# Kernel optimization log

Hardware: AMD Instinct MI355X
Metric: run time of the kernel (lower is better)

Reference implementation:

```python
"""One inference step of a hybrid diffusion / flow-matching backbone (DEPTH layers, shared weights).

Group (i)  context pass : x_prompt (BATCH, SEQ, D_MODEL) context tokens, modulated by c_ctx (D_MODEL,),
                          reading only context tokens in every mixer.
Group (ii) denoising    : x_sample (DEC_BATCH, DEC_SEQ, D_MODEL) latent tokens on a flattened grid of width GRID_W,
                          conditioning c (DEC_BATCH, D_MODEL), cached context tensors for PAST_LEN context tokens.

Each layer: adaLN(SiLU(cond)) -> [RMSNorm, modulate] -> one combined input projection partitioned among
  A: grouped-query attention (q/k RMSNorm, 2-D axial rotary on latent tokens),
  B: multi-head latent attention (low-rank q and kv, decoupled 2-D rotary key),
  C: bidirectional order-2 Hyena long convolution (FFT),
  plus per-branch sigmoid gate columns; branches projected to D_MODEL, gate-merged, one output projection,
  gated residual; then [RMSNorm, modulate] -> ConvFFN (up, centred depthwise conv width 3, SiLU gate, down),
  gated residual. Final RMSNorm.

Cache / state inputs (leading dim DEC_BATCH):
  cache_gqa_k   (DEC_BATCH, DEPTH, PAST_LEN, GQA_KV_HEADS, HEAD_DIM)  normalised context keys of mixer A
  cache_gqa_v   (DEC_BATCH, DEPTH, PAST_LEN, GQA_KV_HEADS, HEAD_DIM)  context values of mixer A
  cache_mla_ckv (DEC_BATCH, DEPTH, PAST_LEN, MLA_KV_RANK)             normalised compressed kv latent of mixer B
  cache_mla_kpe (DEC_BATCH, DEPTH, PAST_LEN, MLA_ROPE)                decoupled rotary key of mixer B (no rotation)

Returns (y_prompt, y_sample, new_gqa_k, new_gqa_v, new_mla_ckv, new_mla_kpe):
  y_prompt    (BATCH, SEQ, D_MODEL)
  y_sample    (DEC_BATCH, DEC_SEQ, D_MODEL)
  new_gqa_k   (BATCH, DEPTH, SEQ, GQA_KV_HEADS, HEAD_DIM)
  new_gqa_v   (BATCH, DEPTH, SEQ, GQA_KV_HEADS, HEAD_DIM)
  new_mla_ckv (BATCH, DEPTH, SEQ, MLA_KV_RANK)
  new_mla_kpe (BATCH, DEPTH, SEQ, MLA_ROPE)
"""
import math
import jax, jax.numpy as jnp
from jax import lax

D_MODEL = 1024
BATCH = 16
SEQ = 256
DEPTH = 2
DEC_BATCH = 4
DEC_SEQ = 2048
PAST_LEN = 256

GRID_W = 64
HEAD_DIM = 64
GQA_Q_HEADS = 8
GQA_KV_HEADS = 2
MLA_HEADS = 8
MLA_Q_RANK = 384
MLA_KV_RANK = 256
MLA_NOPE = 64
MLA_ROPE = 32
MLA_V = 64
HY_CH = 512
HY_ORDER = 2
HY_BANDS = 8
HY_EMB = 1 + 2 * HY_BANDS
HY_FFN = 64
HY_TARGET = 1e-2
HY_FAST_DECAY_PCT = 0.3
HY_SLOW_DECAY_PCT = 1.5
N_BRANCH = 3
BRANCH_W = 512
FFN_DIM = 2816
ROPE_THETA = 10000.0
Q_BLOCK = 128
EPS = 1e-6
MOD_CHUNKS = 6
SPLIT_SIZES = (GQA_Q_HEADS * HEAD_DIM, GQA_KV_HEADS * HEAD_DIM, GQA_KV_HEADS * HEAD_DIM,
               MLA_Q_RANK, MLA_KV_RANK, MLA_ROPE, 3 * HY_CH, N_BRANCH * D_MODEL)
IN_COLS = sum(SPLIT_SIZES)


def _split_points():
    pts, acc = [], 0
    for s in SPLIT_SIZES[:-1]:
        acc += s
        pts.append(acc)
    return pts


def rms_norm(x, g):
    xf = x.astype(jnp.float32)
    y = xf * lax.rsqrt(jnp.mean(xf * xf, axis=-1, keepdims=True) + EPS)
    return (y * g.astype(jnp.float32)).astype(x.dtype)


def grid_rope(L, rot_dim):
    """cos/sin tables (L, rot_dim//2): first half of the pairs use row = t // GRID_W, second half column = t % GRID_W."""
    rows = L // GRID_W
    row = jnp.repeat(jnp.arange(rows, dtype=jnp.float32), GRID_W)
    col = jnp.tile(jnp.arange(GRID_W, dtype=jnp.float32), rows)
    axis_dim = rot_dim // 2
    inv = ROPE_THETA ** (-jnp.arange(0, axis_dim, 2, dtype=jnp.float32) / axis_dim)
    ang = jnp.concatenate([row[:, None] * inv, col[:, None] * inv], axis=-1)
    return jnp.cos(ang), jnp.sin(ang)


def apply_rope(x, rope):
    """x: (B, L, H, R), interleaved pairs rotated by the 2-D grid angles."""
    cos, sin = rope
    shp = x.shape
    xr = x.astype(jnp.float32).reshape(shp[:-1] + (shp[-1] // 2, 2))
    x0, x1 = xr[..., 0], xr[..., 1]
    c = cos[:, None, :]
    s = sin[:, None, :]
    out = jnp.stack([x0 * c - x1 * s, x0 * s + x1 * c], axis=-1).reshape(shp)
    return out.astype(x.dtype)


def blocked_attention(q, k, v, scale):
    """Bidirectional softmax attention swept over 128-query blocks.
    q: (B, Lq, H, Dk); k: (B, Lk, Hkv, Dk); v: (B, Lk, Hkv, Dv) -> (B, Lq, H, Dv)."""
    B, Lq, H, Dk = q.shape
    Hkv = k.shape[2]
    G = H // Hkv
    Dv = v.shape[-1]
    nb = Lq // Q_BLOCK
    qb = jnp.moveaxis(q.reshape(B, nb, Q_BLOCK, Hkv, G, Dk), 1, 0)

    def one_block(qblk):
        s = jnp.einsum("bqhgd,bkhd->bhgqk", qblk, k, preferred_element_type=jnp.float32) * scale
        p = jax.nn.softmax(s, axis=-1).astype(v.dtype)
        return jnp.einsum("bhgqk,bkhd->bqhgd", p, v)

    o = lax.map(one_block, qb)
    return jnp.moveaxis(o, 0, 1).reshape(B, Lq, H, Dv)


def dwconv3(x, w, b):
    """Centred depthwise convolution of width 3 with zero padding. x: (B, L, C), w: (3, C), b: (C,)."""
    xp = jnp.pad(x, ((0, 0), (1, 1), (0, 0)))
    return xp[:, :-2] * w[0] + xp[:, 1:-1] * w[1] + xp[:, 2:] * w[2] + b


def hyena_filters(L, w1, b1, w2, b2, w3, freq):
    """Implicit bidirectional filters for length L; returns rfft of the length-2L circular kernel,
    shape (L+1, HY_ORDER, HY_CH)."""
    f32 = jnp.float32
    t = jnp.arange(L, dtype=f32)
    tn = t / max(L - 1, 1)
    bands = jnp.linspace(1e-4, HY_BANDS - 1, HY_BANDS, dtype=f32)
    ang = (2.0 * math.pi / L) * t[:, None] * bands[None, :]
    z = jnp.concatenate([tn[:, None], jnp.cos(ang), -jnp.sin(ang)], axis=-1)
    freq = freq.astype(f32)
    h = jnp.sin(freq[0] * (z @ w1.astype(f32) + b1.astype(f32)))
    h = jnp.sin(freq[1] * (h @ w2.astype(f32) + b2.astype(f32)))
    h = (h @ w3.astype(f32)).reshape(L, 2, HY_ORDER, HY_CH)
    min_decay = math.log(HY_TARGET) / HY_FAST_DECAY_PCT
    max_decay = math.log(HY_TARGET) / HY_SLOW_DECAY_PCT
    deltas = jnp.abs(jnp.linspace(min_decay, max_decay, HY_CH, dtype=f32))
    window = jnp.exp(-tn[:, None] * deltas[None, :])
    h = h * window[:, None, None, :]
    fwd = h[:, 0]
    bwd = h[1:, 1]
    l1 = jnp.sum(jnp.abs(fwd), axis=0) + jnp.sum(jnp.abs(bwd), axis=0) + EPS
    fwd = fwd / l1
    bwd = bwd / l1
    kern = jnp.concatenate([fwd, jnp.zeros((1, HY_ORDER, HY_CH), f32), bwd[::-1]], axis=0)
    return jnp.fft.rfft(kern, axis=0)


def long_conv(u, kf):
    """Bidirectional long convolution via FFT with zero padding to 2L. u: (B, L, C), kf: (L+1, C)."""
    L = u.shape[1]
    uf = jnp.fft.rfft(u.astype(jnp.float32), n=2 * L, axis=1)
    return jnp.fft.irfft(uf * kf[None], n=2 * L, axis=1)[:, :L].astype(u.dtype)


def hyena_branch(hy_in, lp):
    L = hy_in.shape[1]
    u = dwconv3(hy_in, lp["hy_short_w"], lp["hy_short_b"])
    v, x1, x2 = jnp.split(u, 3, axis=-1)
    kf = hyena_filters(L, lp["hy_w1"], lp["hy_b1"], lp["hy_w2"], lp["hy_b2"], lp["hy_w3"], lp["hy_freq"])
    z = v
    for n, gate in enumerate((x1, x2)):
        z = gate * (long_conv(z, kf[:, n]) + lp["hy_bias"][n] * z)
    return z


def token_mixers(h, lp, ctx_cache, rope_a, rope_b):
    """h: (B, L, D) normalised, modulated tokens. ctx_cache None -> context path (reads only itself);
    otherwise latent path reading its own tokens plus the cached context tensors."""
    B, L, _ = h.shape
    proj = h @ lp["w_in"]
    q_a, k_a, v_a, cq, ckv, kpe, hy_in, gates = jnp.split(proj, _split_points(), axis=-1)
    q_a = rms_norm(q_a.reshape(B, L, GQA_Q_HEADS, HEAD_DIM), lp["gqa_q_norm"])
    k_a = rms_norm(k_a.reshape(B, L, GQA_KV_HEADS, HEAD_DIM), lp["gqa_k_norm"])
    v_a = v_a.reshape(B, L, GQA_KV_HEADS, HEAD_DIM)
    cq = rms_norm(cq, lp["mla_q_norm"])
    q_b = (cq @ lp["mla_w_uq"]).reshape(B, L, MLA_HEADS, MLA_NOPE + MLA_ROPE)
    q_nope, q_pe = q_b[..., :MLA_NOPE], q_b[..., MLA_NOPE:]
    ckv = rms_norm(ckv, lp["mla_kv_norm"])
    kpe = kpe[:, :, None, :]
    if ctx_cache is None:
        new_ctx = (k_a, v_a, ckv, kpe[:, :, 0])
        keys_a, vals_a, ckv_all, kpe_all = k_a, v_a, ckv, kpe
    else:
        new_ctx = None
        q_a = apply_rope(q_a, rope_a)
        q_pe = apply_rope(q_pe, rope_b)
        c_k, c_v, c_ckv, c_kpe = ctx_cache
        keys_a = jnp.concatenate([c_k, apply_rope(k_a, rope_a)], axis=1)
        vals_a = jnp.concatenate([c_v, v_a], axis=1)
        ckv_all = jnp.concatenate([c_ckv, ckv], axis=1)
        kpe_all = jnp.concatenate([c_kpe[:, :, None, :], apply_rope(kpe, rope_b)], axis=1)
    o_a = blocked_attention(q_a, keys_a, vals_a, HEAD_DIM ** -0.5).reshape(B, L, BRANCH_W)
    kv = (ckv_all @ lp["mla_w_ukv"]).reshape(B, -1, MLA_HEADS, MLA_NOPE + MLA_V)
    k_b = jnp.concatenate([kv[..., :MLA_NOPE], jnp.broadcast_to(kpe_all, kv.shape[:-1] + (MLA_ROPE,))], axis=-1)
    q_b = jnp.concatenate([q_nope, q_pe], axis=-1)
    o_b = blocked_attention(q_b, k_b, kv[..., MLA_NOPE:], (MLA_NOPE + MLA_ROPE) ** -0.5).reshape(B, L, BRANCH_W)
    o_c = hyena_branch(hy_in, lp)
    branches = jnp.einsum("nblc,ncd->nbld", jnp.stack([o_a, o_b, o_c]), lp["w_branch"])
    g = jax.nn.sigmoid(gates.reshape(B, L, N_BRANCH, D_MODEL))
    merged = jnp.einsum("blnd,nbld->bld", g, branches)
    return merged @ lp["w_out"], new_ctx


def conv_ffn(h, lp):
    u = dwconv3(h @ lp["ffn_up"], lp["ffn_conv_w"], lp["ffn_conv_b"])
    a, g = jnp.split(u, 2, axis=-1)
    return (jax.nn.silu(g) * a) @ lp["ffn_down"]


def trunk_layer(x, cond, lp, ctx_cache, rope_a, rope_b):
    """x: (B, L, D); cond: (B, D) or (1, D)."""
    mod = (jax.nn.silu(cond) @ lp["w_mod"] + lp["b_mod"])[:, None, :]
    sh1, sc1, g1, sh2, sc2, g2 = jnp.split(mod, MOD_CHUNKS, axis=-1)
    h = rms_norm(x, lp["norm1"]) * (1 + sc1) + sh1
    o, new_ctx = token_mixers(h, lp, ctx_cache, rope_a, rope_b)
    x = x + g1 * o
    h = rms_norm(x, lp["norm2"]) * (1 + sc2) + sh2
    x = x + g2 * conv_ffn(h, lp)
    return x, new_ctx


def setup_inputs(seed: int = 0) -> dict:
    key = jax.random.key(seed)
    keys = iter(jax.random.split(key, 48))
    f32 = jnp.float32
    D = D_MODEL

    def nrm(shape, scale):
        return jax.random.normal(next(keys), shape, f32) * scale

    def gain(shape):
        return 1.0 + nrm(shape, 0.05)

    return {
        "x_prompt": nrm((BATCH, SEQ, D), 1.0),
        "x_sample": nrm((DEC_BATCH, DEC_SEQ, D), 1.0),
        "cache_gqa_k": nrm((DEC_BATCH, DEPTH, PAST_LEN, GQA_KV_HEADS, HEAD_DIM), 1.0),
        "cache_gqa_v": nrm((DEC_BATCH, DEPTH, PAST_LEN, GQA_KV_HEADS, HEAD_DIM), 1.0),
        "cache_mla_ckv": nrm((DEC_BATCH, DEPTH, PAST_LEN, MLA_KV_RANK), 1.0),
        "cache_mla_kpe": nrm((DEC_BATCH, DEPTH, PAST_LEN, MLA_ROPE), 1.0),
        "c": nrm((DEC_BATCH, D), 1.0),
        "c_ctx": nrm((D,), 1.0),
        "w_mod": nrm((DEPTH, D, MOD_CHUNKS * D), 0.5 * D ** -0.5),
        "b_mod": nrm((DEPTH, MOD_CHUNKS * D), 0.01),
        "norm1": gain((DEPTH, D)),
        "norm2": gain((DEPTH, D)),
        "w_in": nrm((DEPTH, D, IN_COLS), D ** -0.5),
        "gqa_q_norm": gain((DEPTH, HEAD_DIM)),
        "gqa_k_norm": gain((DEPTH, HEAD_DIM)),
        "mla_q_norm": gain((DEPTH, MLA_Q_RANK)),
        "mla_kv_norm": gain((DEPTH, MLA_KV_RANK)),
        "mla_w_uq": nrm((DEPTH, MLA_Q_RANK, MLA_HEADS * (MLA_NOPE + MLA_ROPE)), MLA_Q_RANK ** -0.5),
        "mla_w_ukv": nrm((DEPTH, MLA_KV_RANK, MLA_HEADS * (MLA_NOPE + MLA_V)), MLA_KV_RANK ** -0.5),
        "hy_short_w": nrm((DEPTH, 3, 3 * HY_CH), 3 ** -0.5),
        "hy_short_b": nrm((DEPTH, 3 * HY_CH), 0.02),
        "hy_w1": nrm((DEPTH, HY_EMB, HY_FFN), HY_EMB ** -0.5),
        "hy_b1": nrm((DEPTH, HY_FFN), 0.1),
        "hy_w2": nrm((DEPTH, HY_FFN, HY_FFN), HY_FFN ** -0.5),
        "hy_b2": nrm((DEPTH, HY_FFN), 0.1),
        "hy_w3": nrm((DEPTH, HY_FFN, 2 * HY_ORDER * HY_CH), HY_FFN ** -0.5),
        "hy_freq": gain((DEPTH, 2, HY_FFN)),
        "hy_bias": nrm((DEPTH, HY_ORDER, HY_CH), 0.5),
        "w_branch": nrm((DEPTH, N_BRANCH, BRANCH_W, D), BRANCH_W ** -0.5),
        "w_out": nrm((DEPTH, D, D), D ** -0.5),
        "ffn_up": nrm((DEPTH, D, 2 * FFN_DIM), D ** -0.5),
        "ffn_conv_w": nrm((DEPTH, 3, 2 * FFN_DIM), 3 ** -0.5),
        "ffn_conv_b": nrm((DEPTH, 2 * FFN_DIM), 0.02),
        "ffn_down": nrm((DEPTH, FFN_DIM, D), FFN_DIM ** -0.5),
        "final_norm": gain((D,)),
    }


def reference(x_prompt, x_sample, cache_gqa_k, cache_gqa_v, cache_mla_ckv, cache_mla_kpe, c, c_ctx,
              w_mod, b_mod, norm1, norm2, w_in, gqa_q_norm, gqa_k_norm, mla_q_norm, mla_kv_norm,
              mla_w_uq, mla_w_ukv, hy_short_w, hy_short_b, hy_w1, hy_b1, hy_w2, hy_b2, hy_w3, hy_freq,
              hy_bias, w_branch, w_out, ffn_up, ffn_conv_w, ffn_conv_b, ffn_down, final_norm):
    L_lat = x_sample.shape[1]
    rope_a = grid_rope(L_lat, HEAD_DIM)
    rope_b = grid_rope(L_lat, MLA_ROPE)
    xp = x_prompt
    xs = x_sample
    ctx_cond = c_ctx[None, :]
    ks, vs, ckvs, kpes = [], [], [], []
    for l in range(DEPTH):
        lp = dict(w_mod=w_mod[l], b_mod=b_mod[l], norm1=norm1[l], norm2=norm2[l], w_in=w_in[l],
                  gqa_q_norm=gqa_q_norm[l], gqa_k_norm=gqa_k_norm[l], mla_q_norm=mla_q_norm[l],
                  mla_kv_norm=mla_kv_norm[l], mla_w_uq=mla_w_uq[l], mla_w_ukv=mla_w_ukv[l],
                  hy_short_w=hy_short_w[l], hy_short_b=hy_short_b[l], hy_w1=hy_w1[l], hy_b1=hy_b1[l],
                  hy_w2=hy_w2[l], hy_b2=hy_b2[l], hy_w3=hy_w3[l], hy_freq=hy_freq[l], hy_bias=hy_bias[l],
                  w_branch=w_branch[l], w_out=w_out[l], ffn_up=ffn_up[l], ffn_conv_w=ffn_conv_w[l],
                  ffn_conv_b=ffn_conv_b[l], ffn_down=ffn_down[l])
        xp, (k_l, v_l, ckv_l, kpe_l) = trunk_layer(xp, ctx_cond, lp, None, None, None)
        ks.append(k_l)
        vs.append(v_l)
        ckvs.append(ckv_l)
        kpes.append(kpe_l)
        cache_l = (cache_gqa_k[:, l], cache_gqa_v[:, l], cache_mla_ckv[:, l], cache_mla_kpe[:, l])
        xs, _ = trunk_layer(xs, c, lp, cache_l, rope_a, rope_b)
    y_prompt = rms_norm(xp, final_norm)
    y_sample = rms_norm(xs, final_norm)
    new_gqa_k = jnp.stack(ks, axis=1)
    new_gqa_v = jnp.stack(vs, axis=1)
    new_mla_ckv = jnp.stack(ckvs, axis=1)
    new_mla_kpe = jnp.stack(kpes, axis=1)
    return (y_prompt, y_sample, new_gqa_k, new_gqa_v, new_mla_ckv, new_mla_kpe)
```

## Files before the change

### kernel.hip

```cpp
#include <hip/hip_runtime.h>
#include <hip/hip_cooperative_groups.h>
#include <cstdio>
#include <cstdint>
namespace cg = cooperative_groups;
namespace pg8 {
#define PG8_LAS __attribute__((address_space(3)))
typedef unsigned short bf16_t;
typedef short bf16x8 __attribute__((ext_vector_type(8)));
typedef float f32x4 __attribute__((ext_vector_type(4)));
typedef unsigned u32x4 __attribute__((ext_vector_type(4)));
constexpr int BM = 256, BK = 64, HALF = 128, HTB = HALF * BK * 2  , STAGE_BYTES = 8 * HTB, NXCD = 8, WGM = 8;

__host__ __device__ __forceinline__ int lds_byte(int r, int c) { const int st = (r >> 4) * 2 + (c >> 5), rr = r & 15, cc = c & 31, ob = rr * 64 + cc * 2; return st * 1024 + (ob ^ (((ob >> 9) & 1) << 5)); }
__host__ __device__ __forceinline__ void stage_rc(int b, int& R, int& C) { const int st = b / 1024, sb = b % 1024, swz = sb ^ (((sb >> 9) & 1) << 5); R = (st >> 1) * 16 + swz / 64; C = (st & 1) * 32 + (swz % 64) / 2; }
__host__ __device__ __forceinline__ int perm32(int rho) { const int n = rho >> 4, i = rho & 15; return 8 * (i >> 2) + 4 * n + (i & 3); }

struct Unit { int pm, pn; };
struct Gemm { const bf16_t* A; const bf16_t* Bt; int M, N, K, lda, ldb; };

struct StaticOrder {
    int nM, nN, nwg, G, c;
    __host__ __device__ void init(int M, int N, int G_, int c_) { nM = M / BM; nN = N / BM; nwg = nM * nN; G = G_; c = c_; }
    __host__ __device__ bool next(int i, Unit& u) const {
        const long L = (long)i * G + c; if (L >= nwg) return false;
        int wgid = (int)L; { const int q = nwg / NXCD, r = nwg % NXCD, xcd = wgid % NXCD, off = wgid / NXCD; wgid = (xcd < r ? xcd * (q + 1) : r * (q + 1) + (xcd - r) * q) + off; }
        const int nig = WGM * nN, gid = wgid / nig, fm = gid * WGM, gsz = (nM - fm) < WGM ? (nM - fm) : WGM;
        u.pm = fm + ((wgid % nig) % gsz); u.pn = (wgid % nig) / gsz; return true;
    }
    __device__ __forceinline__ void a_ready(const Unit&) const {}
    __device__ __forceinline__ void done(const Unit&) const {}
};

__device__ __forceinline__ unsigned cvt_pk_bf16(float lo, float hi) { unsigned r; asm volatile("v_cvt_pk_bf16_f32 %0, %1, %2" : "=v"(r) : "v"(lo), "v"(hi)); return r; }
__device__ __forceinline__ float sigm(float x) { return 1.f / (1.f + __expf(-x)); }
#define EPI_FOR _Pragma("unroll") for (int ai = 0; ai < 2; ++ai) _Pragma("unroll") for (int m = 0; m < 4; ++m) _Pragma("unroll") for (int bj = 0; bj < 2; ++bj)

template <int ACT  > struct EpiStore {
    static constexpr bool PERM = true, AFTER_DRAIN = false;
    bf16_t* O; int ld;
    __device__ __forceinline__ void operator()(const f32x4 (&acc)[2][2][4][2], const Unit& u, int wr, int wc, int fr, int fq) const {
        const int row0 = u.pm * BM + wr * 64 + fr, col0 = u.pn * BM + wc * 32 + 8 * fq;
        EPI_FOR { f32x4 v0 = acc[ai][bj][m][0], v1 = acc[ai][bj][m][1];
            if (ACT == 1) { v0 = (f32x4){sigm(v0[0]), sigm(v0[1]), sigm(v0[2]), sigm(v0[3])}; v1 = (f32x4){sigm(v1[0]), sigm(v1[1]), sigm(v1[2]), sigm(v1[3])}; }
            u32x4 w; w.x = cvt_pk_bf16(v0[0], v0[1]); w.y = cvt_pk_bf16(v0[2], v0[3]); w.z = cvt_pk_bf16(v1[0], v1[1]); w.w = cvt_pk_bf16(v1[2], v1[3]);
            *(u32x4*)(O + (size_t)(row0 + ai * HALF + m * 16) * ld + col0 + bj * HALF) = w; }
    }
};
struct EpiSeg {
    static constexpr bool PERM = true, AFTER_DRAIN = false;
    bf16_t *QA, *KV, *CQ, *CKV, *HY;
    __device__ __forceinline__ void operator()(const f32x4 (&acc)[2][2][4][2], const Unit& u, int wr, int wc, int fr, int fq) const {
        bf16_t* base; int ld, coff; const int pn = u.pn;
        if (pn < 2) { base = QA; ld = 512; coff = 256 * pn; } else if (pn == 2) { base = KV; ld = 256; coff = 0; } else if (pn < 5) { base = CQ; ld = 512; coff = 256 * (pn - 3); }
        else if (pn == 5) { base = CKV; ld = 256; coff = 0; } else { base = HY; ld = 1536; coff = 256 * (pn - 6); }
        const int row0 = u.pm * BM + wr * 64 + fr, col0 = coff + wc * 32 + 8 * fq;
        EPI_FOR { const f32x4 v0 = acc[ai][bj][m][0], v1 = acc[ai][bj][m][1];
            u32x4 w; w.x = cvt_pk_bf16(v0[0], v0[1]); w.y = cvt_pk_bf16(v0[2], v0[3]); w.z = cvt_pk_bf16(v1[0], v1[1]); w.w = cvt_pk_bf16(v1[2], v1[3]);
            *(u32x4*)(base + (size_t)(row0 + ai * HALF + m * 16) * ld + col0 + bj * HALF) = w; }
    }
};
template <int MODE  > struct EpiMerge {
    static constexpr bool PERM = true, AFTER_DRAIN = false;
    const bf16_t* S; float* Macc; bf16_t* Mbf;
    __device__ __forceinline__ void operator()(const f32x4 (&acc)[2][2][4][2], const Unit& u, int wr, int wc, int fr, int fq) const {
        const int row0 = u.pm * BM + wr * 64 + fr, col0 = u.pn * BM + wc * 32 + 8 * fq;
        EPI_FOR { const size_t off = (size_t)(row0 + ai * HALF + m * 16) * 1024 + col0 + bj * HALF;
            const u32x4 sw = *(const u32x4*)(S + off);
            f32x4 s0 = (f32x4){__uint_as_float(sw.x << 16), __uint_as_float(sw.x & 0xffff0000u), __uint_as_float(sw.y << 16), __uint_as_float(sw.y & 0xffff0000u)};
            f32x4 s1 = (f32x4){__uint_as_float(sw.z << 16), __uint_as_float(sw.z & 0xffff0000u), __uint_as_float(sw.w << 16), __uint_as_float(sw.w & 0xffff0000u)};
            f32x4 v0 = acc[ai][bj][m][0] * s0, v1 = acc[ai][bj][m][1] * s1;
            if (MODE >= 1) { v0 = v0 + *(const f32x4*)(Macc + off); v1 = v1 + *(const f32x4*)(Macc + off + 4); }
            if (MODE <= 1) { *(f32x4*)(Macc + off) = v0; *(f32x4*)(Macc + off + 4) = v1; }
            else { u32x4 w; w.x = cvt_pk_bf16(v0[0], v0[1]); w.y = cvt_pk_bf16(v0[2], v0[3]); w.z = cvt_pk_bf16(v1[0], v1[1]); w.w = cvt_pk_bf16(v1[2], v1[3]); *(u32x4*)(Mbf + off) = w; } }
    }
};
struct EpiResid {
    static constexpr bool PERM = true, AFTER_DRAIN = false;
    float* X; const float* gate;
    __device__ __forceinline__ void operator()(const f32x4 (&acc)[2][2][4][2], const Unit& u, int wr, int wc, int fr, int fq) const {
        const int row0 = u.pm * BM + wr * 64 + fr, col0 = u.pn * BM + wc * 32 + 8 * fq;
        const int mrow = (u.pm < 16) ? 0 : 1 + ((u.pm - 16) >> 3);
        const float* gp = gate + (size_t)mrow * 6144 + col0;
        f32x4 g[2][2];
#pragma unroll
        for (int bj = 0; bj < 2; ++bj) { g[bj][0] = *(const f32x4*)(gp + bj * HALF); g[bj][1] = *(const f32x4*)(gp + bj * HALF + 4); }
        EPI_FOR { float* xp = X + (size_t)(row0 + ai * HALF + m * 16) * 1024 + col0 + bj * HALF;
            const f32x4 x0 = *(const f32x4*)xp, x1 = *(const f32x4*)(xp + 4);
            *(f32x4*)xp = x0 + g[bj][0] * acc[ai][bj][m][0]; *(f32x4*)(xp + 4) = x1 + g[bj][1] * acc[ai][bj][m][1]; }
    }
};

template <class Epi, class Sched, bool ALIGN_EPI = false, bool SP2 = false>
__device__ __forceinline__ void gemm_phase(PG8_LAS unsigned char* lds, const Gemm g, const Sched& S, const Epi& E) {
    int tid_l = threadIdx.x; asm volatile("" : "+v"(tid_l));
    const int tid = tid_l, wid = __builtin_amdgcn_readfirstlane(tid >> 6), lane = tid & 63, wr = wid >> 2, wc = wid & 3, fr = lane & 15, fq = lane >> 4;
    const int K = g.K, nt = K / BK;
    unsigned voffA[2], voffB[2];
#pragma unroll
    for (int i = 0; i < 2; ++i) { int R, C; stage_rc(tid * 16 + i * 8192, R, C); const int Rb = Epi::PERM ? ((R & ~31) + perm32(R & 31)) : R;
        voffA[i] = (unsigned)(R * g.lda + C) * 2u; voffB[i] = (unsigned)(Rb * g.ldb + C) * 2u; }
    const size_t kstep = (size_t)(BK * 2);
    const size_t hstepA = (size_t)HALF * g.lda * 2, hstepB = (size_t)HALF * g.ldb * 2;
    const size_t tstepA = 2 * hstepA, tstepB = 2 * hstepB;
    const unsigned ldsw = (unsigned)wid * 1024u;
    const int aoff = lds_byte(wr * 64 + fr, fq * 8), boff = lds_byte(wc * 32 + fr, fq * 8);
#define PG8_SA(b, h) (((b) * 2 + (h)) * HTB)
#define PG8_SB(b, h) ((4 + (b) * 2 + (h)) * HTB)
#define PG8_STAGE(bufoff, gbase, voff) do { _Pragma("unroll") for (int _i = 0; _i < 2; ++_i) \
        __builtin_amdgcn_global_load_lds((const unsigned*)((const char*)(gbase) + (voff)[_i]), (PG8_LAS unsigned*)(lds + (bufoff) + ldsw + _i * 8192), 16, 0, 0); } while (0)
#define PG8_LDA(dst, b, h) do { _Pragma("unroll") for (int m = 0; m < 4; ++m) _Pragma("unroll") for (int k = 0; k < 2; ++k) dst[m][k] = *(const PG8_LAS bf16x8*)(lds + PG8_SA(b, h) + aoff + m * 2048 + k * 1024); } while (0)
#define PG8_LDB(dst, b, h) do { _Pragma("unroll") for (int n = 0; n < 2; ++n) _Pragma("unroll") for (int k = 0; k < 2; ++k) dst[n][k] = *(const PG8_LAS bf16x8*)(lds + PG8_SB(b, h) + boff + n * 2048 + k * 1024); } while (0)
#define PG8_MMA(ai, bj, At, Bt) do { __builtin_amdgcn_s_setprio(1); _Pragma("unroll") for (int m = 0; m < 4; ++m) _Pragma("unroll") for (int n = 0; n < 2; ++n) _Pragma("unroll") for (int k = 0; k < 2; ++k) \
        acc[ai][bj][m][n] = __builtin_amdgcn_mfma_f32_16x16x32_bf16(Bt[n][k], At[m][k], acc[ai][bj][m][n], 0, 0, 0); __builtin_amdgcn_s_setprio(0); } while (0)
#define PG8_WAIT_V(n) asm volatile("s_waitcnt vmcnt(" #n ")" ::: "memory")
#define PG8_WAIT_L(n) asm volatile("s_waitcnt lgkmcnt(" #n ")" ::: "memory")
#define PG8_BAR __builtin_amdgcn_s_barrier()
#define PG8_SCHED __builtin_amdgcn_sched_barrier(0)
    Unit cur, nxt; int ui = 0;
    if (!S.next(0, cur)) return;
    f32x4 acc[2][2][4][2];
#pragma unroll
    for (int a = 0; a < 2; ++a)
#pragma unroll
        for (int b = 0; b < 2; ++b)
#pragma unroll
            for (int m = 0; m < 4; ++m)
#pragma unroll
                for (int n = 0; n < 2; ++n) acc[a][b][m][n] = (f32x4){0.f, 0.f, 0.f, 0.f};
    bf16x8 At[4][2], B0[2][2], B1[2][2];
    const char* cA = (const char*)g.A + (size_t)cur.pm * tstepA; const char* cB = (const char*)g.Bt + (size_t)cur.pn * tstepB;
    S.a_ready(cur);
    if constexpr (SP2) {
        PG8_STAGE(PG8_SB(0, 0), cB, voffB); PG8_STAGE(PG8_SB(0, 1), cB + hstepB, voffB); PG8_STAGE(PG8_SA(0, 0), cA, voffA); PG8_STAGE(PG8_SA(0, 1), cA + hstepA, voffA);
        if (wr == 1) PG8_BAR;
        PG8_WAIT_V(2); PG8_BAR;
        PG8_STAGE(PG8_SB(1, 0), cB + kstep, voffB); PG8_STAGE(PG8_SA(1, 0), cA + kstep, voffA); PG8_STAGE(PG8_SB(1, 1), cB + hstepB + kstep, voffB);
        PG8_WAIT_V(6); PG8_BAR;
    } else {
        PG8_STAGE(PG8_SB(0, 0), cB, voffB); PG8_STAGE(PG8_SA(0, 0), cA, voffA); PG8_STAGE(PG8_SB(0, 1), cB + hstepB, voffB); PG8_STAGE(PG8_SA(0, 1), cA + hstepA, voffA);
        if (wr == 1) PG8_BAR;
        PG8_WAIT_V(4); PG8_BAR;
        PG8_STAGE(PG8_SB(1, 0), cB + kstep, voffB); PG8_STAGE(PG8_SA(1, 0), cA + kstep, voffA); PG8_STAGE(PG8_SB(1, 1), cB + hstepB + kstep, voffB);
        PG8_WAIT_V(6); PG8_BAR;
    }
    for (;;) {
        const bool has_next = S.next(ui + 1, nxt);
        const char* nA = has_next ? (const char*)g.A + (size_t)nxt.pm * tstepA : cA; const char* nB = has_next ? (const char*)g.Bt + (size_t)nxt.pn * tstepB : cB;
        for (int t = 0; t < nt; t += 2) {
            const bool last = (t == nt - 2);
            const char* a1 = cA + (size_t)(t + 1) * kstep;
            const char* a2 = last ? nA : cA + (size_t)(t + 2) * kstep; const char* b2 = last ? nB : cB + (size_t)(t + 2) * kstep;
            const char* a3 = a2 + kstep; const char* b3 = b2 + kstep;
            if (last && has_next) S.a_ready(nxt);
            if constexpr (SP2) {
            PG8_LDB(B0, 0, 0); PG8_LDB(B1, 0, 1); PG8_SCHED; PG8_LDA(At, 0, 0); PG8_STAGE(PG8_SA(1, 1), a1 + hstepA, voffA);
            PG8_WAIT_V(8); PG8_WAIT_L(0); PG8_BAR; PG8_MMA(0, 0, At, B0); PG8_MMA(0, 1, At, B1); PG8_BAR; PG8_SCHED;
            PG8_LDA(At, 0, 1); PG8_STAGE(PG8_SB(0, 0), b2, voffB); PG8_STAGE(PG8_SB(0, 1), b2 + hstepB, voffB); PG8_STAGE(PG8_SA(0, 0), a2, voffA);
            PG8_WAIT_V(8); PG8_WAIT_L(0); PG8_BAR; PG8_MMA(1, 0, At, B0); PG8_MMA(1, 1, At, B1); PG8_BAR; PG8_SCHED;
            PG8_LDB(B0, 1, 0); PG8_LDB(B1, 1, 1); PG8_SCHED; PG8_LDA(At, 1, 0); PG8_STAGE(PG8_SA(0, 1), a2 + hstepA, voffA);
            PG8_WAIT_V(8); PG8_WAIT_L(0); PG8_BAR; PG8_MMA(0, 0, At, B0); PG8_MMA(0, 1, At, B1); PG8_BAR; PG8_SCHED;
            PG8_LDA(At, 1, 1); PG8_STAGE(PG8_SB(1, 0), b3, voffB); PG8_STAGE(PG8_SB(1, 1), b3 + hstepB, voffB); PG8_STAGE(PG8_SA(1, 0), a3, voffA);
            PG8_WAIT_V(8); PG8_WAIT_L(0); PG8_BAR; PG8_MMA(1, 0, At, B0); PG8_MMA(1, 1, At, B1); PG8_BAR; PG8_SCHED;
            } else {
            PG8_LDB(B0, 0, 0); PG8_SCHED; PG8_LDA(At, 0, 0); PG8_STAGE(PG8_SA(1, 1), a1 + hstepA, voffA);
            PG8_WAIT_L(8); PG8_BAR; PG8_WAIT_L(0); PG8_MMA(0, 0, At, B0); PG8_BAR; PG8_SCHED;
            PG8_LDB(B1, 0, 1); PG8_STAGE(PG8_SB(0, 0), b2, voffB);
            PG8_BAR; PG8_WAIT_L(0); PG8_MMA(0, 1, At, B1); PG8_BAR;
            PG8_LDA(At, 0, 1); PG8_STAGE(PG8_SA(0, 0), a2, voffA);
            PG8_BAR; PG8_WAIT_L(0); PG8_MMA(1, 0, At, B0); PG8_BAR; PG8_SCHED;
            PG8_STAGE(PG8_SB(0, 1), b2 + hstepB, voffB);
            PG8_WAIT_V(6); PG8_BAR; PG8_MMA(1, 1, At, B1); PG8_BAR;
            PG8_LDB(B0, 1, 0); PG8_SCHED; PG8_LDA(At, 1, 0); PG8_STAGE(PG8_SA(0, 1), a2 + hstepA, voffA);
            PG8_WAIT_L(8); PG8_BAR; PG8_WAIT_L(0); PG8_MMA(0, 0, At, B0); PG8_BAR; PG8_SCHED;
            PG8_LDB(B1, 1, 1); PG8_STAGE(PG8_SB(1, 0), b3, voffB);
            PG8_BAR; PG8_WAIT_L(0); PG8_MMA(0, 1, At, B1); PG8_BAR;
            PG8_LDA(At, 1, 1); PG8_STAGE(PG8_SA(1, 0), a3, voffA);
            PG8_BAR; PG8_WAIT_L(0); PG8_MMA(1, 0, At, B0); PG8_BAR; PG8_SCHED;
            PG8_STAGE(PG8_SB(1, 1), b3 + hstepB, voffB);
            PG8_WAIT_V(6); PG8_BAR; PG8_MMA(1, 1, At, B1); PG8_BAR;
            }
        }
        if constexpr (ALIGN_EPI) { if (wr == 0) PG8_BAR; }
        if constexpr (!Epi::AFTER_DRAIN) { E(acc, cur, wr, wc, fr, fq); S.done(cur); }
        if (!has_next) break;
#pragma unroll
        for (int a = 0; a < 2; ++a)
#pragma unroll
            for (int b = 0; b < 2; ++b)
#pragma unroll
                for (int m = 0; m < 4; ++m)
#pragma unroll
                    for (int n = 0; n < 2; ++n) acc[a][b][m][n] = (f32x4){0.f, 0.f, 0.f, 0.f};
        cur = nxt; cA = nA; cB = nB; ++ui;
        if constexpr (ALIGN_EPI) { if (wr == 1) PG8_BAR; }
    }
    PG8_WAIT_V(0);
    if constexpr (!ALIGN_EPI) { if (wr == 0) PG8_BAR; }
    PG8_BAR;
    if constexpr (Epi::AFTER_DRAIN) { E.fused(acc, cur, wr, wc, fr, fq, lds, wid, lane); S.done(cur); }
#undef PG8_SA
#undef PG8_SB
#undef PG8_STAGE
#undef PG8_LDA
#undef PG8_LDB
#undef PG8_MMA
#undef PG8_WAIT_V
#undef PG8_WAIT_L
#undef PG8_BAR
#undef PG8_SCHED
}
}

constexpr int TCTX = 4096, TLAT = 8192, TT = 12288, DM = 1024, NKEYROWS = 13312;
constexpr float EPSN = 1e-6f;
constexpr size_t MiB = 1u << 20;
constexpr size_t WS_MOD = 0, MOD_BYTES = 2 * 5 * 6144 * 4, WS_BAR = 262144, BAR_REGION = 16384, ZERO_BYTES = WS_BAR + 5 * BAR_REGION;
constexpr size_t WS_HID = 1 * MiB;
constexpr size_t WS_WIN = 3 * MiB, WS_WG = 9 * MiB, WS_WUQ = 15 * MiB, WS_WKN = 16 * MiB, WS_WVV = 16 * MiB + 262144, WS_WB = 17 * MiB, WS_WO = 20 * MiB, WS_WUP = 22 * MiB, WS_WDN = 33 * MiB;
constexpr size_t WS_U = 39 * MiB, WS_ACT = 171 * MiB, WS_HBF = 171 * MiB;
constexpr size_t WS_QA = 39 * MiB, WS_KVR = 51 * MiB, WS_CQ = 57 * MiB, WS_CKVR = 69 * MiB, WS_HYR = 75 * MiB, WS_OA = 75 * MiB, WS_OB = 87 * MiB, WS_OC = 99 * MiB;
constexpr size_t WS_UT = 111 * MiB, WS_QB = 147 * MiB, WS_CKVALL = 195 * MiB, WS_KPEALL = 202 * MiB, WS_KNB = 203 * MiB, WS_VTB = 216 * MiB, WS_KA = 229 * MiB, WS_VTA = 233 * MiB;
constexpr size_t WS_S = 111 * MiB, WS_MBF = 135 * MiB, WS_MACC = 195 * MiB, WS_END = 256 * MiB;
constexpr int KA_LAT = 16 * 2 * 256 * 64;
constexpr int UT_LAT = 16 * 1536 * 256;
constexpr int OUT_K = 12582912, OUT_V = 13631488, OUT_CKV = 14680064, OUT_KPE = 16777216;
constexpr int LDS_BYTES = 147456;
constexpr int NPHASE = 24;

#define GAS __attribute__((address_space(1)))
#define LAS __attribute__((address_space(3)))
typedef unsigned short bf16;
typedef unsigned v4u __attribute__((ext_vector_type(4)));
typedef unsigned v2u __attribute__((ext_vector_type(2)));
typedef float f32x4 __attribute__((ext_vector_type(4)));
typedef float f32x16 __attribute__((ext_vector_type(16)));
typedef short bf16x8 __attribute__((ext_vector_type(8)));
typedef short bf16x4 __attribute__((ext_vector_type(4)));
#define LDS_WAIT() asm volatile("s_waitcnt lgkmcnt(0)" ::: "memory")
__device__ __forceinline__ unsigned f2bf(float f) { unsigned u = __builtin_bit_cast(unsigned, f); return (u + 0x7fffu + ((u >> 16) & 1u)) >> 16; }
__device__ __forceinline__ unsigned pk2(float lo, float hi) { return f2bf(lo) | (f2bf(hi) << 16); }
__device__ __forceinline__ float bflo(unsigned w) { return __uint_as_float(w << 16); }
__device__ __forceinline__ float bfhi(unsigned w) { return __uint_as_float(w & 0xffff0000u); }
__device__ __forceinline__ float bf1(bf16 b) { return __uint_as_float(((unsigned)b) << 16); }
__device__ __forceinline__ void fsincos(float x, float& s, float& c) { float rev = x * 0.15915494309189535f; rev = rev - rintf(rev); s = __builtin_amdgcn_sinf(rev); c = __builtin_amdgcn_cosf(rev); }
__device__ __forceinline__ float fsin(float x) { float rev = x * 0.15915494309189535f; rev = rev - rintf(rev); return __builtin_amdgcn_sinf(rev); }
__device__ __forceinline__ float wave_sum(float v) {
#pragma unroll
    for (int o = 1; o < 64; o <<= 1) v += __shfl_xor(v, o);
    return v;
}
__device__ __forceinline__ void rope2(float& x0, float& x1, float ang) { float s, c; fsincos(ang, s, c); const float a = x0 * c - x1 * s, b = x0 * s + x1 * c; x0 = a; x1 = b; }
#define L2_10000 13.287712379549449f

__device__ __forceinline__ void transpose_item(const float* W, size_t ldw, int k0, int n0, bf16* WT, size_t ldt, int drow0, LAS float* scr, int lane) {
#pragma unroll 8
    for (int i = 0; i < 32; ++i) { const int kk = 2 * i + (lane >> 5); scr[kk * 33 + (lane & 31)] = W[(size_t)(k0 + kk) * ldw + n0 + (lane & 31)]; }
    LDS_WAIT(); asm volatile("" ::: "memory");
    const int c = lane & 7;
#pragma unroll
    for (int j = 0; j < 4; ++j) { const int n = (lane >> 3) + 8 * j; const LAS float* s = scr + (8 * c) * 33 + n;
        v4u o; o.x = pk2(s[0 * 33], s[1 * 33]); o.y = pk2(s[2 * 33], s[3 * 33]); o.z = pk2(s[4 * 33], s[5 * 33]); o.w = pk2(s[6 * 33], s[7 * 33]);
        *(v4u*)(WT + (size_t)(drow0 + n) * ldt + k0 + 8 * c) = o; }
    LDS_WAIT(); asm volatile("" ::: "memory");
}

#define XB_TMO      128
#define XB_XCNT(j)  (256  + 64 * (j))
#define XB_XSUB(j)  (1280 + 64 * (j))
#define XB_XGEN(j)  (2304 + 64 * (j))
#define XB_TOP      3328
#define XB_TOPGEN   3392
#define XCD_BAR_WORDS 3456
#define XB_SPIN_CAP (1u << 18)

__device__ __forceinline__ unsigned xb_ld(unsigned* p)              { return __hip_atomic_load(p, __ATOMIC_RELAXED, __HIP_MEMORY_SCOPE_AGENT); }
__device__ __forceinline__ unsigned xb_add(unsigned* p, unsigned v) { return __hip_atomic_fetch_add(p, v, __ATOMIC_RELAXED, __HIP_MEMORY_SCOPE_AGENT); }
__device__ __forceinline__ unsigned xb_xcc_id() { return (unsigned)__builtin_amdgcn_s_getreg((3 << 11) | 20) & 0xFu; }
#define XB_SPIN(cond, bar) do { unsigned _sp = 0; while (cond) { __builtin_amdgcn_s_sleep(1); \
    if ((++_sp & 255u) == 0u) { if (xb_ld(&(bar)[XB_TMO])) break; if (_sp > XB_SPIN_CAP) { atomicAdd(&(bar)[XB_TMO], 1u); break; } } } } while (0)

struct XcdBarrier {
    unsigned* bar; unsigned x;
    volatile LAS unsigned* st;
};

__device__ __forceinline__ XcdBarrier xcd_barrier_post(unsigned* bar, volatile LAS unsigned* st) {
    XcdBarrier b; b.bar = bar; b.x = xb_xcc_id(); b.st = st;
    if (threadIdx.x == 0) (void)xb_add(&bar[XB_XCNT(b.x)], 1u);
    return b;
}
__device__ __forceinline__ void xcd_barrier_complete(unsigned* bar, unsigned x, unsigned& nloc, unsigned& nx) {
    const unsigned G = gridDim.x * gridDim.y * gridDim.z;
    unsigned sum, cnt, mine, sp = 0u;
    for (;;) {
        sum = 0u; cnt = 0u; mine = 0u;
#pragma unroll
        for (unsigned j = 0; j < 16; ++j) { const unsigned c = xb_ld(&bar[XB_XCNT(j)]); sum += c; cnt += (c > 0u) ? 1u : 0u; mine = (j == x) ? c : mine; }
        if (sum == G) break;
        __builtin_amdgcn_s_sleep(1);
        if ((++sp & 255u) == 0u) { if (xb_ld(&bar[XB_TMO])) break; if (sp > XB_SPIN_CAP) { atomicAdd(&bar[XB_TMO], 1u); break; } }
    }
    nloc = mine > 0u ? mine : 1u; nx = cnt > 0u ? cnt : 1u;
}

__device__ __forceinline__ void xcd_barrier(const XcdBarrier& b) {
    asm volatile("s_waitcnt vmcnt(0)" ::: "memory");
    __syncthreads();
    if (threadIdx.x == 0) {
        unsigned* bar = b.bar;
        __builtin_amdgcn_s_waitcnt(0);
        unsigned nloc = b.st[0], nx = b.st[1];
        if (nloc == 0u) { xcd_barrier_complete(bar, b.x, nloc, nx); b.st[0] = nloc; b.st[1] = nx; }
        const unsigned old = xb_add(&bar[XB_XSUB(b.x)], 1u);
        const unsigned gen = old / nloc;
        if (old + 1u == (gen + 1u) * nloc) {
            __builtin_amdgcn_fence(__ATOMIC_RELEASE, "agent");
            asm volatile("s_waitcnt vmcnt(0)" ::: "memory");
            const unsigned og = xb_add(&bar[XB_TOP], 1u);
            const unsigned tg = og / nx;
            if (og + 1u == (tg + 1u) * nx) xb_add(&bar[XB_TOPGEN], 1u);
            else XB_SPIN(xb_ld(&bar[XB_TOPGEN]) == tg, bar);
            __builtin_amdgcn_fence(__ATOMIC_ACQUIRE, "agent");
            xb_add(&bar[XB_XGEN(b.x)], 1u);
            asm volatile("s_waitcnt vmcnt(0)" ::: "memory");
        } else {
            XB_SPIN(xb_ld(&bar[XB_XGEN(b.x)]) == gen, bar);
            __builtin_amdgcn_fence(__ATOMIC_ACQUIRE, "agent");
            asm volatile("s_waitcnt vmcnt(0)" ::: "memory");
        }
    }
    __syncthreads();
}


struct Args { const float* in[35]; float* out; unsigned char* ws; int ph_lo, ph_hi, li, pad; };

__device__ __forceinline__ void wconv_phase(const Args& a, int l, LAS unsigned char* lds, int gw, int NGW, int gt, int NGT, int wave, int lane) {
    LAS float* scr = (LAS float*)(lds + wave * 16384);
    unsigned char* ws = a.ws;
    bf16 *WIN = (bf16*)(ws + WS_WIN), *WG = (bf16*)(ws + WS_WG), *WUQ = (bf16*)(ws + WS_WUQ), *WKN = (bf16*)(ws + WS_WKN), *WVV = (bf16*)(ws + WS_WVV), *WB = (bf16*)(ws + WS_WB), *WO = (bf16*)(ws + WS_WO), *WUP = (bf16*)(ws + WS_WUP), *WDN = (bf16*)(ws + WS_WDN);
    constexpr int I1 = 16 * 189, I2 = 6 * 24, I3 = 4 * 32, I4 = 3 * 8 * 32, I5 = 16 * 32, I6 = 16 * 176, I7 = 44 * 32, NIT = I1 + I2 + I3 + I4 + I5 + I6 + I7;
    for (int it = gw; it < NIT; it += NGW) {
        int r = it;
        if (r < I1) { const int kb = r / 189, n0 = 32 * (r % 189); bf16* dst = WIN; int drow;
            if (n0 < 1152) drow = n0; else if (n0 < 1408) drow = n0 + 128; else if (n0 < 1440) drow = 1152 + (n0 - 1408); else if (n0 < 2976) drow = 1536 + (n0 - 1440); else { dst = WG; drow = n0 - 2976; }
            transpose_item(a.in[12] + (size_t)l * 1024 * 6048, 6048, 64 * kb, n0, dst, 1024, drow, scr, lane); continue; } r -= I1;
        if (r < I2) { const int kb = r / 24, n0 = 32 * (r % 24); transpose_item(a.in[17] + (size_t)l * 384 * 768, 768, 64 * kb, n0, WUQ, 384, n0, scr, lane); continue; } r -= I2;
        if (r < I3) { const int kb = r / 32, n0 = 32 * (r % 32); const int h = n0 >> 7, c0 = n0 & 127;
            transpose_item(a.in[18] + (size_t)l * 256 * 1024, 1024, 64 * kb, n0, (c0 < 64) ? WKN : WVV, 256, h * 64 + (c0 & 63), scr, lane); continue; } r -= I3;
        if (r < I4) { const int n = r / 256, q = r % 256, kb = q / 32, n0 = 32 * (q % 32);
            transpose_item(a.in[28] + ((size_t)l * 3 + n) * 512 * 1024, 1024, 64 * kb, n0, WB + (size_t)n * 1024 * 512, 512, n0, scr, lane); continue; } r -= I4;
        if (r < I5) { const int kb = r / 32, n0 = 32 * (r % 32); transpose_item(a.in[29] + (size_t)l * 1024 * 1024, 1024, 64 * kb, n0, WO, 1024, n0, scr, lane); continue; } r -= I5;
        if (r < I6) { const int kb = r / 176, n0 = 32 * (r % 176); transpose_item(a.in[30] + (size_t)l * 1024 * 5632, 5632, 64 * kb, n0, WUP, 1024, n0, scr, lane); continue; } r -= I6;
        { const int kb = r / 32, n0 = 32 * (r % 32); transpose_item(a.in[33] + (size_t)l * 2816 * 1024, 1024, 64 * kb, n0, WDN, 2816, n0, scr, lane); }
    }
    for (int i = gt; i < 96 * 1024 / 8; i += NGT) *(v4u*)(WIN + (size_t)1184 * 1024 + (size_t)i * 8) = (v4u){0u, 0u, 0u, 0u};
}

__device__ __forceinline__ void norm_phase(const Args& a, int l, int which, bool first, int gw, int NGW, int lane) {
    const float* mod = (const float*)(a.ws + WS_MOD) + (size_t)l * 5 * 6144;
    bf16* HBF = (bf16*)(a.ws + WS_HBF);
    const float* gv = (which == 0) ? a.in[10] + l * 1024 : (which == 1) ? a.in[11] + l * 1024 : a.in[34];
    const int shoff = (which == 0) ? 0 : 3072, scoff = shoff + 1024;
    for (int row = gw; row < TT; row += NGW) {
        const float* src = first ? (row < TCTX ? a.in[0] + (size_t)row * DM : a.in[1] + (size_t)(row - TCTX) * DM) : a.out + (size_t)row * DM;
        f32x4 v[4]; float ss = 0.f;
#pragma unroll
        for (int j = 0; j < 4; ++j) { v[j] = *(const f32x4*)(src + 4 * lane + 256 * j); ss += (v[j].x * v[j].x + v[j].y * v[j].y) + (v[j].z * v[j].z + v[j].w * v[j].w); }
        if (first) {
#pragma unroll
            for (int j = 0; j < 4; ++j) *(f32x4*)(a.out + (size_t)row * DM + 4 * lane + 256 * j) = v[j]; }
        const float rs = rsqrtf(wave_sum(ss) * (1.f / DM) + EPSN);
        const int mrow = row < TCTX ? 0 : 1 + ((row - TCTX) >> 11);
        const float* mp = mod + (size_t)mrow * 6144;
#pragma unroll
        for (int j = 0; j < 4; ++j) { const int col = 4 * lane + 256 * j; const f32x4 g = *(const f32x4*)(gv + col);
            if (which == 2) { *(f32x4*)(a.out + (size_t)row * DM + col) = v[j] * rs * g; }
            else { const f32x4 sc = *(const f32x4*)(mp + scoff + col), sh = *(const f32x4*)(mp + shoff + col);
                const f32x4 y = v[j] * rs * g * (sc + 1.f) + sh;
                *(v2u*)(HBF + (size_t)row * DM + col) = (v2u){pk2(y.x, y.y), pk2(y.z, y.w)}; } }
    }
}
__device__ __forceinline__ void p0_mod_hid(const Args& a, LAS unsigned char* lds, int bid, int G, int tid, int gw, int NGW, int lane) {
    float* mod = (float*)(a.ws + WS_MOD);
    LAS float* sc = (LAS float*)lds;
    for (int it = bid; it < 384; it += G) {
        const int l = it / 192, rem = it % 192, kc = rem / 12, jb = rem % 12;
        if (tid < 320) { const int r = tid >> 6, kk = tid & 63, k = kc * 64 + kk; const float cv = (r == 0) ? a.in[7][k] : a.in[6][(r - 1) * 1024 + k]; sc[tid] = cv / (1.f + __expf(-cv)); }
        __syncthreads();
        const int j = jb * 512 + tid;
        const float* wp = a.in[8] + ((size_t)l * 1024 + kc * 64) * 6144 + j;
        float acc[5] = {0.f, 0.f, 0.f, 0.f, 0.f};
#pragma unroll 8
        for (int kk = 0; kk < 64; ++kk) { const float w = wp[(size_t)kk * 6144];
#pragma unroll
            for (int r = 0; r < 5; ++r) acc[r] += sc[r * 64 + kk] * w; }
        const float bias = (kc == 0) ? a.in[9][l * 6144 + j] : 0.f;
#pragma unroll
        for (int r = 0; r < 5; ++r) atomicAdd(mod + (size_t)(l * 5 + r) * 6144 + j, acc[r] + bias);
        __syncthreads();
    }
    float* HID = (float*)(a.ws + WS_HID);
    for (int it = gw; it < 2 * 2304; it += NGW) {
        const int l = it / 2304, q = it % 2304; const int L = q < 256 ? 256 : 2048, t = q < 256 ? q : q - 256;
        const float tn = (float)t / (float)(L - 1);
        float zi = 0.f;
        if (lane == 0) zi = tn;
        else if (lane <= 16) { const int bi = (lane - 1) & 7; const float band = 1e-4f + (float)bi * ((7.f - 1e-4f) / 7.f); const float ang = (6.283185307179586f / (float)L) * (float)t * band; float s, c; fsincos(ang, s, c); zi = (lane <= 8) ? c : -s; }
        float s1 = a.in[22][l * 64 + lane];
#pragma unroll
        for (int i = 0; i < 17; ++i) s1 += __shfl(zi, i) * a.in[21][(l * 17 + i) * 64 + lane];
        const float h1 = fsin(a.in[26][(l * 2 + 0) * 64 + lane] * s1);
        float s2 = a.in[24][l * 64 + lane];
#pragma unroll 8
        for (int i = 0; i < 64; ++i) s2 += __shfl(h1, i) * a.in[23][(l * 64 + i) * 64 + lane];
        HID[(size_t)it * 64 + lane] = fsin(a.in[26][(l * 2 + 1) * 64 + lane] * s2);
    }
}

__device__ __forceinline__ void post_phase(const Args& a, int l, LAS unsigned char* lds, int bid, int G, int tid, int gw, int NGW, int gt, int NGT, int lane) {
    unsigned char* ws = a.ws;
    bf16 *QA = (bf16*)(ws + WS_QA), *KVR = (bf16*)(ws + WS_KVR), *CQ = (bf16*)(ws + WS_CQ), *CKVR = (bf16*)(ws + WS_CKVR), *HYR = (bf16*)(ws + WS_HYR);
    bf16 *UT = (bf16*)(ws + WS_UT), *CKVALL = (bf16*)(ws + WS_CKVALL), *KPEALL = (bf16*)(ws + WS_KPEALL), *KA = (bf16*)(ws + WS_KA), *VTA = (bf16*)(ws + WS_VTA);
    for (int i = gt; i < 4 * 256 * 128; i += NGT) { const int b = i >> 15, p = (i >> 7) & 255, kvh = (i >> 6) & 1, d = i & 63;
        const size_t s = ((size_t)(b * 2 + l) * 256 + p) * 128 + kvh * 64 + d;
        KA[KA_LAT + ((b * 2 + kvh) * 2304 + p) * 64 + d] = (bf16)f2bf(a.in[2][s]);
        VTA[KA_LAT + ((b * 2 + kvh) * 64 + d) * 2304 + p] = (bf16)f2bf(a.in[3][s]); }
    for (int i = gt; i < 4 * 256 * 256; i += NGT) { const int b = i >> 16, p = (i >> 8) & 255, j = i & 255;
        CKVALL[(size_t)(TCTX + b * 2304 + p) * 256 + j] = (bf16)f2bf(a.in[4][((size_t)(b * 2 + l) * 256 + p) * 256 + j]); }
    for (int i = gt; i < 4 * 256 * 32; i += NGT) { const int b = i >> 13, p = (i >> 5) & 255, j = i & 31;
        KPEALL[(size_t)(TCTX + b * 2304 + p) * 32 + j] = (bf16)f2bf(a.in[5][((size_t)(b * 2 + l) * 256 + p) * 32 + j]); }
    const float *gq = a.in[13] + l * 64, *gk = a.in[14] + l * 64, *gcq = a.in[15] + l * 384, *gkv = a.in[16] + l * 256;
    for (int row = gw; row < TT; row += NGW) {
        const bool lat = row >= TCTX;
        const int b = lat ? (row - TCTX) >> 11 : row >> 8, t = lat ? (row - TCTX) & 2047 : row & 255;
        const float grow = (float)(t >> 6), gcol = (float)(t & 63);
        const int keyrow = lat ? TCTX + b * 2304 + 256 + t : row;
        { v4u w = *(const v4u*)(QA + (size_t)row * 512 + 8 * lane);
          float x[8] = {bflo(w.x), bfhi(w.x), bflo(w.y), bfhi(w.y), bflo(w.z), bfhi(w.z), bflo(w.w), bfhi(w.w)};
          float ss = 0.f;
#pragma unroll
          for (int j = 0; j < 8; ++j) ss += x[j] * x[j];
          ss += __shfl_xor(ss, 1); ss += __shfl_xor(ss, 2); ss += __shfl_xor(ss, 4);
          const float rs = rsqrtf(ss * (1.f / 64.f) + EPSN); const int d0 = 8 * (lane & 7);
#pragma unroll
          for (int j = 0; j < 8; ++j) x[j] = x[j] * rs * gq[d0 + j];
          if (lat) {
#pragma unroll
              for (int k = 0; k < 4; ++k) { const int i = 4 * (lane & 7) + k; const float inv = __builtin_amdgcn_exp2f(-(float)(i & 15) * (L2_10000 / 16.f)); rope2(x[2 * k], x[2 * k + 1], (i < 16 ? grow : gcol) * inv); } }
          *(v4u*)(QA + (size_t)row * 512 + 8 * lane) = (v4u){pk2(x[0], x[1]), pk2(x[2], x[3]), pk2(x[4], x[5]), pk2(x[6], x[7])}; }
        { const v2u w = *(const v2u*)(KVR + (size_t)row * 256 + 4 * lane);
          float x[4] = {bflo(w.x), bfhi(w.x), bflo(w.y), bfhi(w.y)};
          float ss = (x[0] * x[0] + x[1] * x[1]) + (x[2] * x[2] + x[3] * x[3]);
          ss += __shfl_xor(ss, 1); ss += __shfl_xor(ss, 2); ss += __shfl_xor(ss, 4); ss += __shfl_xor(ss, 8);
          const int kvh = (lane >> 4) & 1, d0 = 4 * (lane & 15);
          if (lane < 32) {
              const float rs = rsqrtf(ss * (1.f / 64.f) + EPSN);
#pragma unroll
              for (int j = 0; j < 4; ++j) x[j] = x[j] * rs * gk[d0 + j];
              if (!lat) { *(f32x4*)(a.out + OUT_K + ((size_t)(b * 2 + l) * 256 + t) * 128 + kvh * 64 + d0) = (f32x4){x[0], x[1], x[2], x[3]};
                  *(v2u*)(KA + ((size_t)(b * 2 + kvh) * 256 + t) * 64 + d0) = (v2u){pk2(x[0], x[1]), pk2(x[2], x[3])}; }
              else {
#pragma unroll
                  for (int k = 0; k < 2; ++k) { const int i = 2 * (lane & 15) + k; const float inv = __builtin_amdgcn_exp2f(-(float)(i & 15) * (L2_10000 / 16.f)); rope2(x[2 * k], x[2 * k + 1], (i < 16 ? grow : gcol) * inv); }
                  *(v2u*)(KA + KA_LAT + ((size_t)(b * 2 + kvh) * 2304 + 256 + t) * 64 + d0) = (v2u){pk2(x[0], x[1]), pk2(x[2], x[3])}; }
          } else {
              if (!lat) { *(f32x4*)(a.out + OUT_V + ((size_t)(b * 2 + l) * 256 + t) * 128 + kvh * 64 + d0) = (f32x4){x[0], x[1], x[2], x[3]};
#pragma unroll
                  for (int j = 0; j < 4; ++j) VTA[((size_t)(b * 2 + kvh) * 64 + d0 + j) * 256 + t] = (bf16)f2bf(x[j]); }
              else {
#pragma unroll
                  for (int j = 0; j < 4; ++j) VTA[KA_LAT + ((size_t)(b * 2 + kvh) * 64 + d0 + j) * 2304 + 256 + t] = (bf16)f2bf(x[j]); }
          } }
        { unsigned* p = (unsigned*)(CQ + (size_t)row * 512 + 6 * lane);
          const unsigned w0 = p[0], w1 = p[1], w2 = p[2];
          float x[6] = {bflo(w0), bfhi(w0), bflo(w1), bfhi(w1), bflo(w2), bfhi(w2)};
          float ss = 0.f;
#pragma unroll
          for (int j = 0; j < 6; ++j) ss += x[j] * x[j];
          const float rs = rsqrtf(wave_sum(ss) * (1.f / 384.f) + EPSN);
#pragma unroll
          for (int j = 0; j < 6; ++j) x[j] = x[j] * rs * gcq[6 * lane + j];
          p[0] = pk2(x[0], x[1]); p[1] = pk2(x[2], x[3]); p[2] = pk2(x[4], x[5]);
          if (lane < 16) { const unsigned w = *(const unsigned*)(CQ + (size_t)row * 512 + 384 + 2 * lane); float y0 = bflo(w), y1 = bfhi(w);
              if (!lat) { a.out[OUT_KPE + ((size_t)(b * 2 + l) * 256 + t) * 32 + 2 * lane] = y0; a.out[OUT_KPE + ((size_t)(b * 2 + l) * 256 + t) * 32 + 2 * lane + 1] = y1; }
              else { const float inv = __builtin_amdgcn_exp2f(-(float)(lane & 7) * (L2_10000 / 8.f)); rope2(y0, y1, (lane < 8 ? grow : gcol) * inv); }
              *(unsigned*)(KPEALL + (size_t)keyrow * 32 + 2 * lane) = pk2(y0, y1); } }
        { const v2u w = *(const v2u*)(CKVR + (size_t)row * 256 + 4 * lane);
          float x[4] = {bflo(w.x), bfhi(w.x), bflo(w.y), bfhi(w.y)};
          const float ss = (x[0] * x[0] + x[1] * x[1]) + (x[2] * x[2] + x[3] * x[3]);
          const float rs = rsqrtf(wave_sum(ss) * (1.f / 256.f) + EPSN);
#pragma unroll
          for (int j = 0; j < 4; ++j) x[j] = x[j] * rs * gkv[4 * lane + j];
          if (!lat) *(f32x4*)(a.out + OUT_CKV + ((size_t)(b * 2 + l) * 256 + t) * 256 + 4 * lane) = (f32x4){x[0], x[1], x[2], x[3]};
          *(v2u*)(CKVALL + (size_t)keyrow * 256 + 4 * lane) = (v2u){pk2(x[0], x[1]), pk2(x[2], x[3])}; }
    }
    LAS float* tile = (LAS float*)lds;
    const float *sw = a.in[19] + (size_t)l * 3 * 1536, *sb = a.in[20] + (size_t)l * 1536;
    for (int it = bid; it < 192 * 24; it += G) {
        const int tb = it / 24, cb = it % 24, row0 = tb * 64;
        const bool lat = row0 >= TCTX; const int L = lat ? 2048 : 256;
        const int b = lat ? (row0 - TCTX) >> 11 : row0 >> 8, t0 = lat ? (row0 - TCTX) & 2047 : row0 & 255;
        { const int rr = tid >> 3, c8 = tid & 7; const v4u w = *(const v4u*)(HYR + (size_t)(row0 + rr) * 1536 + cb * 64 + 8 * c8);
          LAS float* tp = tile + (rr + 1) * 65 + 8 * c8;
          tp[0] = bflo(w.x); tp[1] = bfhi(w.x); tp[2] = bflo(w.y); tp[3] = bfhi(w.y); tp[4] = bflo(w.z); tp[5] = bfhi(w.z); tp[6] = bflo(w.w); tp[7] = bfhi(w.w); }
        if (tid < 16) { const int which = tid >> 3, c8 = tid & 7; const bool ok = which ? (t0 + 64 < L) : (t0 > 0); const int rsrc = which ? row0 + 64 : row0 - 1;
          v4u w = (v4u){0u, 0u, 0u, 0u}; if (ok) w = *(const v4u*)(HYR + (size_t)rsrc * 1536 + cb * 64 + 8 * c8);
          LAS float* tp = tile + (which ? 65 : 0) * 65 + 8 * c8;
          tp[0] = bflo(w.x); tp[1] = bfhi(w.x); tp[2] = bflo(w.y); tp[3] = bfhi(w.y); tp[4] = bflo(w.z); tp[5] = bfhi(w.z); tp[6] = bflo(w.w); tp[7] = bfhi(w.w); }
        __syncthreads();
        { const int c = tid >> 3, tc = tid & 7, cg_ = cb * 64 + c; const float w0 = sw[cg_], w1 = sw[1536 + cg_], w2 = sw[3072 + cg_], bb = sb[cg_];
          float u[8];
#pragma unroll
          for (int k = 0; k < 8; ++k) { const int tr = 8 * tc + k; u[k] = w0 * tile[tr * 65 + c] + w1 * tile[(tr + 1) * 65 + c] + w2 * tile[(tr + 2) * 65 + c] + bb; }
          const size_t base = lat ? (size_t)UT_LAT + ((size_t)b * 1536 + cg_) * 2048 : ((size_t)b * 1536 + cg_) * 256;
          *(v4u*)(UT + base + t0 + 8 * tc) = (v4u){pk2(u[0], u[1]), pk2(u[2], u[3]), pk2(u[4], u[5]), pk2(u[6], u[7])}; }
        __syncthreads();
    }
}

__device__ __forceinline__ void ffnconv_phase(const Args& a, int l, int gt, int NGT) {
    const bf16* U = (const bf16*)(a.ws + WS_U); bf16* ACT = (bf16*)(a.ws + WS_ACT);
    const float *cw = a.in[31] + (size_t)l * 3 * 5632, *cb = a.in[32] + (size_t)l * 5632;
    for (int idx = gt; idx < 768 * 352; idx += NGT) {
        const int tb = idx / 352, ch = idx % 352, row0 = tb * 16, c0 = ch * 8;
        const bool lat = row0 >= TCTX; const int t0 = lat ? (row0 - TCTX) & 2047 : row0 & 255, L = lat ? 2048 : 256;
        float pa[8], ca[8], pg[8], cg2[8];
        { v4u w = (v4u){0u, 0u, 0u, 0u}, w2 = w;
          if (t0 > 0) { w = *(const v4u*)(U + (size_t)(row0 - 1) * 5632 + c0); w2 = *(const v4u*)(U + (size_t)(row0 - 1) * 5632 + 2816 + c0); }
          pa[0] = bflo(w.x); pa[1] = bfhi(w.x); pa[2] = bflo(w.y); pa[3] = bfhi(w.y); pa[4] = bflo(w.z); pa[5] = bfhi(w.z); pa[6] = bflo(w.w); pa[7] = bfhi(w.w);
          pg[0] = bflo(w2.x); pg[1] = bfhi(w2.x); pg[2] = bflo(w2.y); pg[3] = bfhi(w2.y); pg[4] = bflo(w2.z); pg[5] = bfhi(w2.z); pg[6] = bflo(w2.w); pg[7] = bfhi(w2.w);
          w = *(const v4u*)(U + (size_t)row0 * 5632 + c0); w2 = *(const v4u*)(U + (size_t)row0 * 5632 + 2816 + c0);
          ca[0] = bflo(w.x); ca[1] = bfhi(w.x); ca[2] = bflo(w.y); ca[3] = bfhi(w.y); ca[4] = bflo(w.z); ca[5] = bfhi(w.z); ca[6] = bflo(w.w); ca[7] = bfhi(w.w);
          cg2[0] = bflo(w2.x); cg2[1] = bfhi(w2.x); cg2[2] = bflo(w2.y); cg2[3] = bfhi(w2.y); cg2[4] = bflo(w2.z); cg2[5] = bfhi(w2.z); cg2[6] = bflo(w2.w); cg2[7] = bfhi(w2.w); }
        for (int i = 0; i < 16; ++i) {
            float na[8], ng[8];
            v4u w = (v4u){0u, 0u, 0u, 0u}, w2 = w;
            if (t0 + i + 1 < L) { w = *(const v4u*)(U + (size_t)(row0 + i + 1) * 5632 + c0); w2 = *(const v4u*)(U + (size_t)(row0 + i + 1) * 5632 + 2816 + c0); }
            na[0] = bflo(w.x); na[1] = bfhi(w.x); na[2] = bflo(w.y); na[3] = bfhi(w.y); na[4] = bflo(w.z); na[5] = bfhi(w.z); na[6] = bflo(w.w); na[7] = bfhi(w.w);
            ng[0] = bflo(w2.x); ng[1] = bfhi(w2.x); ng[2] = bflo(w2.y); ng[3] = bfhi(w2.y); ng[4] = bflo(w2.z); ng[5] = bfhi(w2.z); ng[6] = bflo(w2.w); ng[7] = bfhi(w2.w);
            float o[8];
#pragma unroll
            for (int j = 0; j < 8; ++j) {
                const float av = cw[c0 + j] * pa[j] + cw[5632 + c0 + j] * ca[j] + cw[2 * 5632 + c0 + j] * na[j] + cb[c0 + j];
                const float gv = cw[2816 + c0 + j] * pg[j] + cw[5632 + 2816 + c0 + j] * cg2[j] + cw[2 * 5632 + 2816 + c0 + j] * ng[j] + cb[2816 + c0 + j];
                o[j] = gv / (1.f + __expf(-gv)) * av; pa[j] = ca[j]; ca[j] = na[j]; pg[j] = cg2[j]; cg2[j] = ng[j]; }
            *(v4u*)(ACT + (size_t)(row0 + i) * 2816 + c0) = (v4u){pk2(o[0], o[1]), pk2(o[2], o[3]), pk2(o[4], o[5]), pk2(o[6], o[7])};
        }
    }
}
template <int DK>
__device__ __forceinline__ void attn_unit(LAS unsigned char* lds, int tid, const bf16* Qp, int qpitch, const bf16* Kp, int kpitch, const bf16* Kpe, const bf16* Vt, size_t vpitch,
                                          int nkeys, bf16* Op, int opitch, float sl2, bool rope, int pos0) {
    constexpr int NS = DK / 16;
    asm volatile("" : "+v"(tid));
    const int lane = tid & 63, wave = tid >> 6, r = lane & 31, h = lane >> 5;
    bf16x8 qf[NS];
    { const bf16* qrow = Qp + (size_t)(wave * 32 + r) * qpitch;
#pragma unroll
      for (int s = 0; s < NS; ++s) qf[s] = *(const bf16x8*)(qrow + 16 * s + 8 * h);
      if (DK == 96 && rope) { const int t = pos0 + wave * 32 + r; const float grow = (float)(t >> 6), gcol = (float)(t & 63);
#pragma unroll
          for (int sp = 0; sp < 2; ++sp) { bf16x8 v = qf[NS - 2 + sp];
#pragma unroll
              for (int k = 0; k < 4; ++k) { float x0 = bf1((bf16)v[2 * k]), x1 = bf1((bf16)v[2 * k + 1]);
                  const float inv = __builtin_amdgcn_exp2f(-(float)(4 * h + k) * (L2_10000 / 8.f)); rope2(x0, x1, (sp == 0 ? grow : gcol) * inv);
                  v[2 * k] = (short)f2bf(x0); v[2 * k + 1] = (short)f2bf(x1); }
              qf[NS - 2 + sp] = v; } } }
    const int kkey = tid >> 3, kch = tid & 7, pkey = tid >> 2, pch = tid & 3;
    f32x16 o0, o1;
#pragma unroll
    for (int i = 0; i < 16; ++i) { o0[i] = 0.f; o1[i] = 0.f; }
    float mrun = -__builtin_inff(), lrun = 0.f;
    v4u rk, rv, rp = (v4u){0u, 0u, 0u, 0u};
    const int ntile = nkeys >> 6;
#define ATT_LOAD(kt) do { const int key0 = (kt) * 64; rk = *(const v4u*)(Kp + (size_t)(key0 + kkey) * kpitch + 8 * kch); rv = *(const v4u*)(Vt + (size_t)kkey * vpitch + key0 + 8 * kch); \
        if (DK == 96 && tid < 256) rp = *(const v4u*)(Kpe + (size_t)(key0 + pkey) * 32 + 8 * pch); } while (0)
#define ATT_WRITE(buf) do { *(LAS v4u*)(lds + (buf) * 13312 + kkey * 208 + kch * 16) = rk; *(LAS v4u*)(lds + 26624 + (buf) * 9216 + kkey * 144 + kch * 16) = rv; \
        if (DK == 96 && tid < 256) *(LAS v4u*)(lds + (buf) * 13312 + pkey * 208 + 128 + pch * 16) = rp; } while (0)
    ATT_LOAD(0); ATT_WRITE(0); __syncthreads();
    for (int kt = 0; kt < ntile; ++kt) {
        const int buf = kt & 1;
        if (kt + 1 < ntile) ATT_LOAD(kt + 1);
        const LAS unsigned char* kb = lds + buf * 13312; const LAS unsigned char* vb = lds + 26624 + buf * 9216;
        f32x16 s0, s1;
#pragma unroll
        for (int i = 0; i < 16; ++i) { s0[i] = 0.f; s1[i] = 0.f; }
#pragma unroll
        for (int s = 0; s < NS; ++s) {
            const bf16x8 a0 = *(const LAS bf16x8*)(kb + r * 208 + (16 * s + 8 * h) * 2), a1 = *(const LAS bf16x8*)(kb + (32 + r) * 208 + (16 * s + 8 * h) * 2);
            s0 = __builtin_amdgcn_mfma_f32_32x32x16_bf16(a0, qf[s], s0, 0, 0, 0); s1 = __builtin_amdgcn_mfma_f32_32x32x16_bf16(a1, qf[s], s1, 0, 0, 0); }
        float mx = s0[0];
#pragma unroll
        for (int i = 1; i < 16; ++i) mx = fmaxf(mx, s0[i]);
#pragma unroll
        for (int i = 0; i < 16; ++i) mx = fmaxf(mx, s1[i]);
        mx = fmaxf(mx, __shfl_xor(mx, 32));
        const float mnew = fmaxf(mrun, mx), alpha = __builtin_amdgcn_exp2f((mrun - mnew) * sl2), nm = mnew * sl2;
        float sum = 0.f;
#pragma unroll
        for (int i = 0; i < 16; ++i) { s0[i] = __builtin_amdgcn_exp2f(s0[i] * sl2 - nm); s1[i] = __builtin_amdgcn_exp2f(s1[i] * sl2 - nm); sum += s0[i] + s1[i]; }
        lrun = lrun * alpha + sum; mrun = mnew;
#pragma unroll
        for (int i = 0; i < 16; ++i) { o0[i] *= alpha; o1[i] *= alpha; }
#pragma unroll
        for (int sub = 0; sub < 2; ++sub) {
#pragma unroll
            for (int s2 = 0; s2 < 2; ++s2) {
                bf16x8 pb;
#pragma unroll
                for (int e = 0; e < 8; ++e) pb[e] = (short)f2bf(sub == 0 ? s0[8 * s2 + e] : s1[8 * s2 + e]);
                const int kofs = (32 * sub + 16 * s2 + 4 * h) * 2;
#pragma unroll
                for (int slab = 0; slab < 2; ++slab) {
                    const LAS unsigned char* vp = vb + (32 * slab + r) * 144 + kofs;
                    const bf16x4 lo = *(const LAS bf16x4*)vp, hi = *(const LAS bf16x4*)(vp + 16);
                    const bf16x8 va = (bf16x8){lo[0], lo[1], lo[2], lo[3], hi[0], hi[1], hi[2], hi[3]};
                    if (slab == 0) o0 = __builtin_amdgcn_mfma_f32_32x32x16_bf16(va, pb, o0, 0, 0, 0); else o1 = __builtin_amdgcn_mfma_f32_32x32x16_bf16(va, pb, o1, 0, 0, 0); } } }
        if (kt + 1 < ntile) ATT_WRITE(buf ^ 1);
        __syncthreads();
    }
#undef ATT_LOAD
#undef ATT_WRITE
    const float ltot = lrun + __shfl_xor(lrun, 32), inv = 1.f / ltot;
    bf16* orow = Op + (size_t)(wave * 32 + r) * opitch;
#pragma unroll
    for (int g4 = 0; g4 < 4; ++g4) {
        *(v2u*)(orow + 8 * g4 + 4 * h) = (v2u){pk2(o0[4 * g4] * inv, o0[4 * g4 + 1] * inv), pk2(o0[4 * g4 + 2] * inv, o0[4 * g4 + 3] * inv)};
        *(v2u*)(orow + 32 + 8 * g4 + 4 * h) = (v2u){pk2(o1[4 * g4] * inv, o1[4 * g4 + 1] * inv), pk2(o1[4 * g4 + 2] * inv, o1[4 * g4 + 3] * inv)}; }
}

template <bool LAT>
__device__ __forceinline__ void hyena_unit(const Args& a, int l, int c, LAS unsigned char* lds, int tid) {
    constexpr int L = LAT ? 2048 : 256, NB = LAT ? 4 : 16, NE = L / 16, NCH = L / 4, NW = LAT ? 8 : 4, ASH = LAT ? 2 : 4;
    asm volatile("" : "+v"(tid));
    const int lane = tid & 63, wave = tid >> 6, r = lane & 31, h = lane >> 5;
    const bf16* UT = (const bf16*)(a.ws + WS_UT) + (LAT ? UT_LAT : 0);
    bf16* OC = (bf16*)(a.ws + WS_OC);
    const float* HID = (const float*)(a.ws + WS_HID) + ((size_t)l * 2304 + (LAT ? 256 : 0)) * 64;
    LAS bf16* U = (LAS bf16*)lds; LAS bf16* X = (LAS bf16*)(lds + 16384); LAS float* FT = (LAS float*)(lds + 32768); LAS unsigned char* GC = lds + 65536;
    LAS float* W3 = (LAS float*)(lds + 131200); LAS float* RED = (LAS float*)(lds + 132224);
    for (int q = tid; q < NB * L / 8; q += 512) { const int b = q / (L / 8), off = (q % (L / 8)) * 8;
        *(LAS v4u*)(U + b * L + off) = *(const v4u*)(UT + ((size_t)b * 1536 + c) * L + off);
        *(LAS v4u*)(X + b * L + off) = *(const v4u*)(UT + ((size_t)b * 1536 + 512 + c) * L + off); }
    if (tid < 256) { const int j = tid >> 2, k = tid & 3; W3[k * 64 + j] = a.in[25][((size_t)l * 64 + j) * 2048 + (k >> 1) * 1024 + (k & 1) * 512 + c]; }
    __syncthreads();
    { const float dmin = -15.350567286626973f, dmax = -3.0701134573253945f;
      const float delta = fabsf(dmin + (float)c * ((dmax - dmin) / 511.f));
      float p0 = 0.f, p1 = 0.f;
      for (int t = tid; t < L; t += 512) {
          float s[4] = {0.f, 0.f, 0.f, 0.f};
#pragma unroll 4
          for (int j4 = 0; j4 < 16; ++j4) { const f32x4 hv = *(const f32x4*)(HID + (size_t)t * 64 + 4 * j4);
#pragma unroll
              for (int k = 0; k < 4; ++k) s[k] += hv.x * W3[k * 64 + 4 * j4] + hv.y * W3[k * 64 + 4 * j4 + 1] + hv.z * W3[k * 64 + 4 * j4 + 2] + hv.w * W3[k * 64 + 4 * j4 + 3]; }
          const float win = __expf(-((float)t / (float)(L - 1)) * delta);
#pragma unroll
          for (int k = 0; k < 4; ++k) { s[k] *= win; FT[k * L + t] = s[k]; }
          p0 += fabsf(s[0]) + (t >= 1 ? fabsf(s[2]) : 0.f); p1 += fabsf(s[1]) + (t >= 1 ? fabsf(s[3]) : 0.f); }
      p0 = wave_sum(p0); p1 = wave_sum(p1);
      if (lane == 0) { RED[2 * wave] = p0; RED[2 * wave + 1] = p1; } }
    __syncthreads();
    const int col = 32 * wave + r, ca = col >> ASH, cbat = col & (NB - 1);
    const int a_lo = (32 * wave) >> ASH, a_hi = (32 * wave + 31) >> ASH;
    const int rowbase = LAT ? TCTX + cbat * 2048 : cbat * 256;
#pragma unroll 1
    for (int n = 0; n < 2; ++n) {
        float l1s = 0.f;
#pragma unroll
        for (int w = 0; w < 8; ++w) l1s += RED[2 * w + n];
        const float invl1 = 1.f / (l1s + EPSN);
        for (int e = tid; e < 8 * NCH * 8; e += 512) { const int k = e / (NCH * 8), y = (e >> 3) % NCH, j = e & 7; const int m = L - (8 * y + k + j);
            float v = 0.f; if (m >= 0 && m < L) v = FT[n * L + m]; else if (m < 0 && m > -L) v = FT[(2 + n) * L - m];
            *(LAS bf16*)(GC + (k * 513 + y) * 16 + 2 * j) = (bf16)f2bf(v * invl1); }
        __syncthreads();
        f32x16 acc;
#pragma unroll
        for (int i = 0; i < 16; ++i) acc[i] = 0.f;
        if (wave < NW) {
            const int lam_lo = 2 * a_lo - (NE - 1), lam_hi = 2 * a_hi;
            for (int lam = lam_lo; lam <= lam_hi; ++lam) {
                const int xs = 8 * h - r - 16 * lam + L;
                const bf16x8 af = *(const LAS bf16x8*)(GC + ((xs & 7) * 513 + (xs >> 3)) * 16);
                const int e = 2 * ca - lam;
                bf16x8 bfr = (bf16x8){0, 0, 0, 0, 0, 0, 0, 0};
                if (e >= 0 && e < NE) bfr = *(const LAS bf16x8*)(U + cbat * L + 16 * e + 8 * h);
                acc = __builtin_amdgcn_mfma_f32_32x32x16_bf16(af, bfr, acc, 0, 0, 0);
            }
        }
        const float bias = a.in[27][((size_t)l * 2 + n) * 512 + c];
        float z[16];
        if (wave < NW) {
#pragma unroll
            for (int g4 = 0; g4 < 4; ++g4) { const int t0 = 32 * ca + 8 * g4 + 4 * h;
                const v2u uw = *(const LAS v2u*)(U + cbat * L + t0), xw = *(const LAS v2u*)(X + cbat * L + t0);
                const float uv[4] = {bflo(uw.x), bfhi(uw.x), bflo(uw.y), bfhi(uw.y)}, xv[4] = {bflo(xw.x), bfhi(xw.x), bflo(xw.y), bfhi(xw.y)};
#pragma unroll
                for (int k = 0; k < 4; ++k) z[4 * g4 + k] = xv[k] * (acc[4 * g4 + k] + bias * uv[k]); }
        }
        __syncthreads();
        if (n == 0) {
            if (wave < NW) {
#pragma unroll
                for (int g4 = 0; g4 < 4; ++g4) *(LAS v2u*)(U + cbat * L + 32 * ca + 8 * g4 + 4 * h) = (v2u){pk2(z[4 * g4], z[4 * g4 + 1]), pk2(z[4 * g4 + 2], z[4 * g4 + 3])}; }
            for (int q = tid; q < NB * L / 8; q += 512) { const int b = q / (L / 8), off = (q % (L / 8)) * 8;
                *(LAS v4u*)(X + b * L + off) = *(const v4u*)(UT + ((size_t)b * 1536 + 1024 + c) * L + off); }
        } else if (wave < NW) {
#pragma unroll
            for (int g4 = 0; g4 < 4; ++g4)
#pragma unroll
                for (int k = 0; k < 4; ++k) OC[(size_t)(rowbase + 32 * ca + 8 * g4 + 4 * h + k) * 512 + c] = (bf16)f2bf(z[4 * g4 + k]);
        }
    }
    __syncthreads();
}
#ifndef PHMASK
#define PHMASK 0x1fff
#endif
#define PH_ON(k) (((PHMASK) >> (k)) & 1)
template <class T> __device__ __forceinline__ T* asglobal(T* p) { return (T*)(GAS T*)p; }
__global__ void __launch_bounds__(512, 2) mega_fwd(Args a) {
    extern __shared__ __attribute__((aligned(16))) unsigned char lds_raw[];
    LAS unsigned char* lds = (LAS unsigned char*)lds_raw;
    cg::grid_group grid = cg::this_grid();
    const int G = gridDim.x, bid = blockIdx.x, NGW = G * 8, NGT = G * 512;
    using pg8::Gemm; using pg8::StaticOrder;
    const int ph_lo = a.ph_lo, ph_hi = a.ph_hi;
    volatile LAS unsigned* MISC = (volatile LAS unsigned*)(lds + LDS_BYTES - 64);
    if (threadIdx.x < 16) MISC[threadIdx.x] = 0u;
    __syncthreads();
    XcdBarrier bar = xcd_barrier_post((unsigned*)(a.ws + WS_BAR + (size_t)a.li * BAR_REGION), MISC);
#pragma unroll 1
    for (int ph = ph_lo; ph < ph_hi; ++ph) {
        int tid = threadIdx.x; asm volatile("" : "+v"(tid));
        unsigned char* ws = a.ws; asm volatile("" : "+s"(ws));
        const int lane = tid & 63, wave = __builtin_amdgcn_readfirstlane(tid >> 6), gw = bid * 8 + wave, gt = bid * 512 + tid;
        const int l = (ph >= 1 && ph < 23) ? (ph - 1) / 11 : 0, sub = (ph >= 1 && ph < 23) ? (ph - 1) % 11 : -1;
        float* mod = (float*)(ws + WS_MOD) + (size_t)l * 5 * 6144;
        if (PH_ON(11) && ph == 0) { p0_mod_hid(a, lds, bid, G, tid, gw, NGW, lane); wconv_phase(a, 0, lds, gw, NGW, gt, NGT, wave, lane); }
        else if (PH_ON(12) && ph == 23) { norm_phase(a, 0, 2, false, gw, NGW, lane); }
        else if (PH_ON(0) && sub == 0) { if (l == 1) wconv_phase(a, 1, lds, gw, NGW, gt, NGT, wave, lane); norm_phase(a, l, 0, l == 0, gw, NGW, lane); }
        else if (PH_ON(1) && sub == 1) {
            Gemm g{(const bf16*)(ws + WS_HBF), (const bf16*)(ws + WS_WIN), TT, 3072, 1024, 1024, 1024}; StaticOrder S; S.init(TT, 3072, G, bid);
            pg8::EpiSeg E{(bf16*)(ws + WS_QA), (bf16*)(ws + WS_KVR), (bf16*)(ws + WS_CQ), (bf16*)(ws + WS_CKVR), (bf16*)(ws + WS_HYR)};
            pg8::gemm_phase<pg8::EpiSeg, StaticOrder, true, true>(lds, g, S, E);
        }
        else if (PH_ON(2) && sub == 2) { post_phase(a, l, lds, bid, G, tid, gw, NGW, gt, NGT, lane); }
        else if (PH_ON(3) && sub == 3) {
#pragma unroll 1
            for (int q = 0; q < 3; ++q) {
                Gemm g; StaticOrder S; pg8::EpiStore<0> E;
                if (q == 0) { g = Gemm{(const bf16*)(ws + WS_CQ), (const bf16*)(ws + WS_WUQ), TT, 768, 384, 512, 384}; S.init(TT, 768, G, bid); E = pg8::EpiStore<0>{(bf16*)(ws + WS_QB), 768}; }
                else if (q == 1) { g = Gemm{(const bf16*)(ws + WS_CKVALL), (const bf16*)(ws + WS_WKN), NKEYROWS, 512, 256, 256, 256}; S.init(NKEYROWS, 512, G, (bid + G - 144 % G) % G); E = pg8::EpiStore<0>{(bf16*)(ws + WS_KNB), 512}; }
                else { g = Gemm{(const bf16*)(ws + WS_WVV), (const bf16*)(ws + WS_CKVALL), 512, NKEYROWS, 256, 256, 256}; S.init(512, NKEYROWS, G, (bid + G - 248 % G) % G); E = pg8::EpiStore<0>{(bf16*)(ws + WS_VTB), NKEYROWS}; }
                pg8::gemm_phase<pg8::EpiStore<0>, StaticOrder, true, true>(lds, g, S, E);
            }
        }
        else if (PH_ON(4) && sub == 4) {
            const bf16 *QA = (const bf16*)(ws + WS_QA), *QB = (const bf16*)(ws + WS_QB), *KA = (const bf16*)(ws + WS_KA), *VTA = (const bf16*)(ws + WS_VTA);
            const bf16 *KNB = (const bf16*)(ws + WS_KNB), *VTB = (const bf16*)(ws + WS_VTB), *KPE = (const bf16*)(ws + WS_KPEALL);
            bf16 *OA = (bf16*)(ws + WS_OA), *OB = (bf16*)(ws + WS_OB);
            const float slA = 0.125f * 1.4426950408889634f, slB = 0.10206207261596575f * 1.4426950408889634f;
            for (int it = bid; it < 1792; it += G) {
                if (it < 256 || (it >= 1024 && it < 1152)) {
                    const bool lat = it < 256; const int u = lat ? it : it - 1024;
                    const int b = lat ? u >> 6 : u >> 3, hh = lat ? (u >> 3) & 7 : u & 7, qb = lat ? u & 7 : 0;
                    const int row0 = lat ? TCTX + b * 2048 + qb * 256 : b * 256, key0 = lat ? TCTX + b * 2304 : b * 256;
                    attn_unit<96>(lds, tid, QB + (size_t)row0 * 768 + hh * 96, 768, KNB + (size_t)key0 * 512 + hh * 64, 512, KPE + (size_t)key0 * 32, VTB + (size_t)(hh * 64) * NKEYROWS + key0, NKEYROWS,
                                  lat ? 2304 : 256, OB + (size_t)row0 * 512 + hh * 64, 512, slB, lat, qb * 256);
                } else if (it < 512 || (it >= 1152 && it < 1280)) {
                    const bool lat = it < 512; const int u = lat ? it - 256 : it - 1152;
                    const int b = lat ? u >> 6 : u >> 3, hh = lat ? (u >> 3) & 7 : u & 7, qb = lat ? u & 7 : 0, kvh = hh >> 2;
                    const int row0 = lat ? TCTX + b * 2048 + qb * 256 : b * 256, nk = lat ? 2304 : 256;
                    const size_t kbase = lat ? (size_t)KA_LAT + (size_t)(b * 2 + kvh) * 2304 * 64 : (size_t)(b * 2 + kvh) * 256 * 64;
                    attn_unit<64>(lds, tid, QA + (size_t)row0 * 512 + hh * 64, 512, KA + kbase, 64, nullptr, VTA + kbase, nk, nk, OA + (size_t)row0 * 512 + hh * 64, 512, slA, false, 0);
                } else if (it < 1024) { hyena_unit<true>(a, l, it - 512, lds, tid); }
                else { hyena_unit<false>(a, l, it - 1280, lds, tid); }
            }
        }
        else if (PH_ON(5) && sub == 5) {
            const bf16* HBF = (const bf16*)(ws + WS_HBF); bf16* Sg = (bf16*)(ws + WS_S); float* MACC = (float*)(ws + WS_MACC); bf16* MBF = (bf16*)(ws + WS_MBF);
#pragma unroll 1
            for (int n = 0; n < 3; ++n) {
                { Gemm g{HBF, (const bf16*)(ws + WS_WG) + (size_t)n * 1024 * 1024, TT, 1024, 1024, 1024, 1024}; StaticOrder S; S.init(TT, 1024, G, bid);
                  pg8::EpiStore<1> E{Sg, 1024}; pg8::gemm_phase<pg8::EpiStore<1>, StaticOrder, true, true>(lds, g, S, E); }
                Gemm g{(const bf16*)(ws + WS_OA) + (size_t)n * TT * 512, (const bf16*)(ws + WS_WB) + (size_t)n * 1024 * 512, TT, 1024, 512, 512, 512}; StaticOrder S; S.init(TT, 1024, G, bid);
                if (n == 0) { pg8::EpiMerge<0> E{Sg, MACC, MBF}; pg8::gemm_phase<pg8::EpiMerge<0>, StaticOrder, true, true>(lds, g, S, E); }
                else if (n == 1) { pg8::EpiMerge<1> E{Sg, MACC, MBF}; pg8::gemm_phase<pg8::EpiMerge<1>, StaticOrder, true, true>(lds, g, S, E); }
                else { pg8::EpiMerge<2> E{Sg, MACC, MBF}; pg8::gemm_phase<pg8::EpiMerge<2>, StaticOrder, true, true>(lds, g, S, E); }
            }
        }
        else if (PH_ON(6) && sub == 6) {
            Gemm g{(const bf16*)(ws + WS_MBF), (const bf16*)(ws + WS_WO), TT, 1024, 1024, 1024, 1024}; StaticOrder S; S.init(TT, 1024, G, bid);
            pg8::EpiResid E{a.out, mod + 2048}; pg8::gemm_phase<pg8::EpiResid, StaticOrder, true, true>(lds, g, S, E);
        }
        else if (PH_ON(7) && sub == 7) { norm_phase(a, l, 1, false, gw, NGW, lane); }
        else if (PH_ON(8) && sub == 8) {
            Gemm g{(const bf16*)(ws + WS_HBF), (const bf16*)(ws + WS_WUP), TT, 5632, 1024, 1024, 1024}; StaticOrder S; S.init(TT, 5632, G, bid);
            pg8::EpiStore<0> E{(bf16*)(ws + WS_U), 5632}; pg8::gemm_phase<pg8::EpiStore<0>, StaticOrder, true, true>(lds, g, S, E);
        }
        else if (PH_ON(9) && sub == 9) { ffnconv_phase(a, l, gt, NGT); }
        else if (PH_ON(10) && sub == 10) {
            Gemm g{(const bf16*)(ws + WS_ACT), (const bf16*)(ws + WS_WDN), TT, 1024, 2816, 2816, 2816}; StaticOrder S; S.init(TT, 1024, G, bid);
            pg8::EpiResid E{a.out, mod + 5120}; pg8::gemm_phase<pg8::EpiResid, StaticOrder, true, true>(lds, g, S, E);
        }
#ifdef EXTRA_SYNCS
        for (int q = 0; q < EXTRA_SYNCS; ++q) { __syncthreads(); grid.sync(); }
#endif
        if (ph + 1 < ph_hi) { if (ph == ph_lo) { __syncthreads(); grid.sync(); } else xcd_barrier(bar); }
    }
}

extern "C" void kernel_launch(void* const* d_in, const int* in_sizes, int n_in, void* d_out, int out_size, void* d_ws, size_t ws_size, hipStream_t stream) {
    static int grid = 0;
    if (grid == 0) {
        if (n_in != 35 || ws_size < WS_END) { fprintf(stderr, "kernel_launch: unexpected n_in %d / ws %zu\n", n_in, ws_size); grid = -1; return; }
        int dev = 0, cus = 0, per_cu = 0;
        if (hipGetDevice(&dev) != hipSuccess || hipDeviceGetAttribute(&cus, hipDeviceAttributeMultiprocessorCount, dev) != hipSuccess) { grid = -1; return; }
        if (hipFuncSetAttribute((const void*)mega_fwd, hipFuncAttributeMaxDynamicSharedMemorySize, LDS_BYTES) != hipSuccess) { fprintf(stderr, "kernel_launch: hipFuncSetAttribute failed\n"); grid = -1; return; }
        if (hipOccupancyMaxActiveBlocksPerMultiprocessor(&per_cu, (const void*)mega_fwd, 512, LDS_BYTES) != hipSuccess || per_cu < 1) { fprintf(stderr, "kernel_launch: occupancy query says %d\n", per_cu); per_cu = 1; }
        (void)hipGetLastError();
        grid = cus;
    }
    if (grid < 0) return;
    if (hipMemsetAsync((char*)d_ws + WS_MOD, 0, ZERO_BYTES, stream) != hipSuccess) { fprintf(stderr, "kernel_launch: memset failed\n"); return; }
    Args a{};
    for (int i = 0; i < 35; ++i) a.in[i] = (const float*)d_in[i];
    a.out = (float*)d_out; a.ws = (unsigned char*)d_ws;
#if defined(MK_PER_PHASE)
    for (int p = 0; p < NPHASE; ++p) { a.ph_lo = p; a.ph_hi = p + 1; a.li = 0; void* args[] = {&a};
        hipError_t e = hipLaunchCooperativeKernel((const void*)mega_fwd, dim3(grid), dim3(512), args, LDS_BYTES, stream);
        if (e != hipSuccess) { fprintf(stderr, "launch %d failed: %s\n", p, hipGetErrorString(e)); break; } }
#else
#if defined(PROBE_SUB)
    { const int k0 = 1 + PROBE_SUB, k1 = 12 + PROBE_SUB; const int cuts[6][2] = {{0, k0 + 1}, {k0, k0 + 1}, {k0 + 1, k1 + 1}, {k1, k1 + 1}, {k1 + 1, NPHASE}, {0, 0}};
      for (int c = 0; c < 5; ++c) { a.ph_lo = cuts[c][0]; a.ph_hi = cuts[c][1]; a.li = c; if (a.ph_lo >= a.ph_hi) continue; void* args[] = {&a};
          hipError_t e = hipLaunchCooperativeKernel((const void*)mega_fwd, dim3(grid), dim3(512), args, LDS_BYTES, stream);
          if (e != hipSuccess) { fprintf(stderr, "cooperative launch failed: %s\n", hipGetErrorString(e)); break; } } }
#elif defined(PROBE_CUTS)
    { const int k0 = 1 + PROBE_CUTS, k1 = 12 + PROBE_CUTS; const int cuts[4][2] = {{0, k0 + 1}, {k0 + 1, k1 + 1}, {k1 + 1, NPHASE}, {0, 0}};
      for (int c = 0; c < 3; ++c) { a.ph_lo = cuts[c][0]; a.ph_hi = cuts[c][1]; a.li = c; if (a.ph_lo >= a.ph_hi) continue; void* args[] = {&a};
          hipError_t e = hipLaunchCooperativeKernel((const void*)mega_fwd, dim3(grid), dim3(512), args, LDS_BYTES, stream);
          if (e != hipSuccess) { fprintf(stderr, "cooperative launch failed: %s\n", hipGetErrorString(e)); break; } } }
#else
    a.ph_lo = 0; a.ph_hi = NPHASE; void* args[] = {&a};
    hipError_t e = hipLaunchCooperativeKernel((const void*)mega_fwd, dim3(grid), dim3(512), args, LDS_BYTES, stream);
    if (e != hipSuccess) fprintf(stderr, "cooperative launch failed: %s (grid %d)\n", hipGetErrorString(e), grid);
#endif
#endif
}
```

Baseline: 2.453 ms.

## Use global address-space pointers, batch norm rows, unroll Hyena MFMA loop, remapped attention

Casts workspace and input pointers to the global address space and asserts they are global, so the compiler can emit global rather than flat memory instructions. Norm phase now loads four rows before reducing, giving more memory-level parallelism. The Hyena convolution MFMA loop gets two accumulators with software-prefetched operands. Attention unit indices are remapped for a 256-block grid to improve XCD locality, and the first-phase grid.sync is replaced by the XCD barrier. Probe hooks are added as well. Risks include correctness if the barrier replacement or the index remap is wrong.

```diff
diff --git a/kernel.hip b/kernel.hip
--- a/kernel.hip
+++ b/kernel.hip
@@ -31,6 +31,9 @@
     __device__ __forceinline__ void done(const Unit&) const {}
 };
 
+#ifndef GAS
+#define GAS __attribute__((address_space(1)))
+#endif
 __device__ __forceinline__ unsigned cvt_pk_bf16(float lo, float hi) { unsigned r; asm volatile("v_cvt_pk_bf16_f32 %0, %1, %2" : "=v"(r) : "v"(lo), "v"(hi)); return r; }
 __device__ __forceinline__ float sigm(float x) { return 1.f / (1.f + __expf(-x)); }
 #define EPI_FOR _Pragma("unroll") for (int ai = 0; ai < 2; ++ai) _Pragma("unroll") for (int m = 0; m < 4; ++m) _Pragma("unroll") for (int bj = 0; bj < 2; ++bj)
@@ -43,7 +46,7 @@
         EPI_FOR { f32x4 v0 = acc[ai][bj][m][0], v1 = acc[ai][bj][m][1];
             if (ACT == 1) { v0 = (f32x4){sigm(v0[0]), sigm(v0[1]), sigm(v0[2]), sigm(v0[3])}; v1 = (f32x4){sigm(v1[0]), sigm(v1[1]), sigm(v1[2]), sigm(v1[3])}; }
             u32x4 w; w.x = cvt_pk_bf16(v0[0], v0[1]); w.y = cvt_pk_bf16(v0[2], v0[3]); w.z = cvt_pk_bf16(v1[0], v1[1]); w.w = cvt_pk_bf16(v1[2], v1[3]);
-            *(u32x4*)(O + (size_t)(row0 + ai * HALF + m * 16) * ld + col0 + bj * HALF) = w; }
+            *(GAS u32x4*)(O + (size_t)(row0 + ai * HALF + m * 16) * ld + col0 + bj * HALF) = w; }
     }
 };
 struct EpiSeg {
@@ -56,7 +59,7 @@
         const int row0 = u.pm * BM + wr * 64 + fr, col0 = coff + wc * 32 + 8 * fq;
         EPI_FOR { const f32x4 v0 = acc[ai][bj][m][0], v1 = acc[ai][bj][m][1];
             u32x4 w; w.x = cvt_pk_bf16(v0[0], v0[1]); w.y = cvt_pk_bf16(v0[2], v0[3]); w.z = cvt_pk_bf16(v1[0], v1[1]); w.w = cvt_pk_bf16(v1[2], v1[3]);
-            *(u32x4*)(base + (size_t)(row0 + ai * HALF + m * 16) * ld + col0 + bj * HALF) = w; }
+            *(GAS u32x4*)(base + (size_t)(row0 + ai * HALF + m * 16) * ld + col0 + bj * HALF) = w; }
     }
 };
 template <int MODE  > struct EpiMerge {
@@ -65,13 +68,13 @@
     __device__ __forceinline__ void operator()(const f32x4 (&acc)[2][2][4][2], const Unit& u, int wr, int wc, int fr, int fq) const {
         const int row0 = u.pm * BM + wr * 64 + fr, col0 = u.pn * BM + wc * 32 + 8 * fq;
         EPI_FOR { const size_t off = (size_t)(row0 + ai * HALF + m * 16) * 1024 + col0 + bj * HALF;
-            const u32x4 sw = *(const u32x4*)(S + off);
+            const u32x4 sw = *(const GAS u32x4*)(S + off);
             f32x4 s0 = (f32x4){__uint_as_float(sw.x << 16), __uint_as_float(sw.x & 0xffff0000u), __uint_as_float(sw.y << 16), __uint_as_float(sw.y & 0xffff0000u)};
             f32x4 s1 = (f32x4){__uint_as_float(sw.z << 16), __uint_as_float(sw.z & 0xffff0000u), __uint_as_float(sw.w << 16), __uint_as_float(sw.w & 0xffff0000u)};
             f32x4 v0 = acc[ai][bj][m][0] * s0, v1 = acc[ai][bj][m][1] * s1;
-            if (MODE >= 1) { v0 = v0 + *(const f32x4*)(Macc + off); v1 = v1 + *(const f32x4*)(Macc + off + 4); }
-            if (MODE <= 1) { *(f32x4*)(Macc + off) = v0; *(f32x4*)(Macc + off + 4) = v1; }
-            else { u32x4 w; w.x = cvt_pk_bf16(v0[0], v0[1]); w.y = cvt_pk_bf16(v0[2], v0[3]); w.z = cvt_pk_bf16(v1[0], v1[1]); w.w = cvt_pk_bf16(v1[2], v1[3]); *(u32x4*)(Mbf + off) = w; } }
+            if (MODE >= 1) { v0 = v0 + *(const GAS f32x4*)(Macc + off); v1 = v1 + *(const GAS f32x4*)(Macc + off + 4); }
+            if (MODE <= 1) { *(GAS f32x4*)(Macc + off) = v0; *(GAS f32x4*)(Macc + off + 4) = v1; }
+            else { u32x4 w; w.x = cvt_pk_bf16(v0[0], v0[1]); w.y = cvt_pk_bf16(v0[2], v0[3]); w.z = cvt_pk_bf16(v1[0], v1[1]); w.w = cvt_pk_bf16(v1[2], v1[3]); *(GAS u32x4*)(Mbf + off) = w; } }
     }
 };
 struct EpiResid {
@@ -83,10 +86,10 @@
         const float* gp = gate + (size_t)mrow * 6144 + col0;
         f32x4 g[2][2];
 #pragma unroll
-        for (int bj = 0; bj < 2; ++bj) { g[bj][0] = *(const f32x4*)(gp + bj * HALF); g[bj][1] = *(const f32x4*)(gp + bj * HALF + 4); }
+        for (int bj = 0; bj < 2; ++bj) { g[bj][0] = *(const GAS f32x4*)(gp + bj * HALF); g[bj][1] = *(const GAS f32x4*)(gp + bj * HALF + 4); }
         EPI_FOR { float* xp = X + (size_t)(row0 + ai * HALF + m * 16) * 1024 + col0 + bj * HALF;
-            const f32x4 x0 = *(const f32x4*)xp, x1 = *(const f32x4*)(xp + 4);
-            *(f32x4*)xp = x0 + g[bj][0] * acc[ai][bj][m][0]; *(f32x4*)(xp + 4) = x1 + g[bj][1] * acc[ai][bj][m][1]; }
+            const f32x4 x0 = *(const GAS f32x4*)xp, x1 = *(const GAS f32x4*)(xp + 4);
+            *(GAS f32x4*)xp = x0 + g[bj][0] * acc[ai][bj][m][0]; *(GAS f32x4*)(xp + 4) = x1 + g[bj][1] * acc[ai][bj][m][1]; }
     }
 };
 
@@ -227,7 +230,9 @@
 constexpr int LDS_BYTES = 147456;
 constexpr int NPHASE = 24;
 
+#ifndef GAS
 #define GAS __attribute__((address_space(1)))
+#endif
 #define LAS __attribute__((address_space(3)))
 typedef unsigned short bf16;
 typedef unsigned v4u __attribute__((ext_vector_type(4)));
@@ -260,7 +265,7 @@
 #pragma unroll
     for (int j = 0; j < 4; ++j) { const int n = (lane >> 3) + 8 * j; const LAS float* s = scr + (8 * c) * 33 + n;
         v4u o; o.x = pk2(s[0 * 33], s[1 * 33]); o.y = pk2(s[2 * 33], s[3 * 33]); o.z = pk2(s[4 * 33], s[5 * 33]); o.w = pk2(s[6 * 33], s[7 * 33]);
-        *(v4u*)(WT + (size_t)(drow0 + n) * ldt + k0 + 8 * c) = o; }
+        *(GAS v4u*)(WT + (size_t)(drow0 + n) * ldt + k0 + 8 * c) = o; }
     LDS_WAIT(); asm volatile("" ::: "memory");
 }
 
@@ -354,31 +359,40 @@
         if (r < I6) { const int kb = r / 176, n0 = 32 * (r % 176); transpose_item(a.in[30] + (size_t)l * 1024 * 5632, 5632, 64 * kb, n0, WUP, 1024, n0, scr, lane); continue; } r -= I6;
         { const int kb = r / 32, n0 = 32 * (r % 32); transpose_item(a.in[33] + (size_t)l * 2816 * 1024, 1024, 64 * kb, n0, WDN, 2816, n0, scr, lane); }
     }
-    for (int i = gt; i < 96 * 1024 / 8; i += NGT) *(v4u*)(WIN + (size_t)1184 * 1024 + (size_t)i * 8) = (v4u){0u, 0u, 0u, 0u};
+    for (int i = gt; i < 96 * 1024 / 8; i += NGT) *(GAS v4u*)(WIN + (size_t)1184 * 1024 + (size_t)i * 8) = (v4u){0u, 0u, 0u, 0u};
 }
 
 __device__ __forceinline__ void norm_phase(const Args& a, int l, int which, bool first, int gw, int NGW, int lane) {
-    const float* mod = (const float*)(a.ws + WS_MOD) + (size_t)l * 5 * 6144;
-    bf16* HBF = (bf16*)(a.ws + WS_HBF);
-    const float* gv = (which == 0) ? a.in[10] + l * 1024 : (which == 1) ? a.in[11] + l * 1024 : a.in[34];
+    const GAS float* mod = (const GAS float*)(a.ws + WS_MOD) + (size_t)l * 5 * 6144;
+    GAS bf16* HBF = (GAS bf16*)(a.ws + WS_HBF);
+    const GAS float* gv = (const GAS float*)((which == 0) ? a.in[10] + l * 1024 : (which == 1) ? a.in[11] + l * 1024 : a.in[34]);
+    GAS float* outp = (GAS float*)a.out;
     const int shoff = (which == 0) ? 0 : 3072, scoff = shoff + 1024;
-    for (int row = gw; row < TT; row += NGW) {
-        const float* src = first ? (row < TCTX ? a.in[0] + (size_t)row * DM : a.in[1] + (size_t)(row - TCTX) * DM) : a.out + (size_t)row * DM;
-        f32x4 v[4]; float ss = 0.f;
-#pragma unroll
-        for (int j = 0; j < 4; ++j) { v[j] = *(const f32x4*)(src + 4 * lane + 256 * j); ss += (v[j].x * v[j].x + v[j].y * v[j].y) + (v[j].z * v[j].z + v[j].w * v[j].w); }
-        if (first) {
-#pragma unroll
-            for (int j = 0; j < 4; ++j) *(f32x4*)(a.out + (size_t)row * DM + 4 * lane + 256 * j) = v[j]; }
-        const float rs = rsqrtf(wave_sum(ss) * (1.f / DM) + EPSN);
-        const int mrow = row < TCTX ? 0 : 1 + ((row - TCTX) >> 11);
-        const float* mp = mod + (size_t)mrow * 6144;
-#pragma unroll
-        for (int j = 0; j < 4; ++j) { const int col = 4 * lane + 256 * j; const f32x4 g = *(const f32x4*)(gv + col);
-            if (which == 2) { *(f32x4*)(a.out + (size_t)row * DM + col) = v[j] * rs * g; }
-            else { const f32x4 sc = *(const f32x4*)(mp + scoff + col), sh = *(const f32x4*)(mp + shoff + col);
-                const f32x4 y = v[j] * rs * g * (sc + 1.f) + sh;
-                *(v2u*)(HBF + (size_t)row * DM + col) = (v2u){pk2(y.x, y.y), pk2(y.z, y.w)}; } }
+    #pragma unroll 1
+    for (int row0 = gw; row0 < TT; row0 += 4 * NGW) {
+        f32x4 v[4][4];
+#pragma unroll
+        for (int q = 0; q < 4; ++q) { const int row = row0 + q * NGW; const int rr = row < TT ? row : row0;
+            const GAS float* src = first ? (const GAS float*)(rr < TCTX ? a.in[0] + (size_t)rr * DM : a.in[1] + (size_t)(rr - TCTX) * DM) : (const GAS float*)(outp + (size_t)rr * DM);
+#pragma unroll
+            for (int j = 0; j < 4; ++j) v[q][j] = *(const GAS f32x4*)(src + 4 * lane + 256 * j); }
+#pragma unroll
+        for (int q = 0; q < 4; ++q) { const int row = row0 + q * NGW; if (row >= TT) continue;
+            float ss = 0.f;
+#pragma unroll
+            for (int j = 0; j < 4; ++j) ss += (v[q][j].x * v[q][j].x + v[q][j].y * v[q][j].y) + (v[q][j].z * v[q][j].z + v[q][j].w * v[q][j].w);
+            if (first) {
+#pragma unroll
+                for (int j = 0; j < 4; ++j) *(GAS f32x4*)(outp + (size_t)row * DM + 4 * lane + 256 * j) = v[q][j]; }
+            const float rs = rsqrtf(wave_sum(ss) * (1.f / DM) + EPSN);
+            const int mrow = row < TCTX ? 0 : 1 + ((row - TCTX) >> 11);
+            const GAS float* mp = mod + (size_t)mrow * 6144;
+#pragma unroll
+            for (int j = 0; j < 4; ++j) { const int col = 4 * lane + 256 * j; const f32x4 g = *(const GAS f32x4*)(gv + col);
+                if (which == 2) { *(GAS f32x4*)(outp + (size_t)row * DM + col) = v[q][j] * rs * g; }
+                else { const f32x4 sc = *(const GAS f32x4*)(mp + scoff + col), sh = *(const GAS f32x4*)(mp + shoff + col);
+                    const f32x4 y = v[q][j] * rs * g * (sc + 1.f) + sh;
+                    *(GAS v2u*)(HBF + (size_t)row * DM + col) = (v2u){pk2(y.x, y.y), pk2(y.z, y.w)}; } } }
     }
 }
 __device__ __forceinline__ void p0_mod_hid(const Args& a, LAS unsigned char* lds, int bid, int G, int tid, int gw, int NGW, int lane) {
@@ -389,7 +403,7 @@
         if (tid < 320) { const int r = tid >> 6, kk = tid & 63, k = kc * 64 + kk; const float cv = (r == 0) ? a.in[7][k] : a.in[6][(r - 1) * 1024 + k]; sc[tid] = cv / (1.f + __expf(-cv)); }
         __syncthreads();
         const int j = jb * 512 + tid;
-        const float* wp = a.in[8] + ((size_t)l * 1024 + kc * 64) * 6144 + j;
+        const GAS float* wp = (const GAS float*)(a.in[8] + ((size_t)l * 1024 + kc * 64) * 6144 + j);
         float acc[5] = {0.f, 0.f, 0.f, 0.f, 0.f};
 #pragma unroll 8
         for (int kk = 0; kk < 64; ++kk) { const float w = wp[(size_t)kk * 6144];
@@ -420,8 +434,9 @@
 
 __device__ __forceinline__ void post_phase(const Args& a, int l, LAS unsigned char* lds, int bid, int G, int tid, int gw, int NGW, int gt, int NGT, int lane) {
     unsigned char* ws = a.ws;
-    bf16 *QA = (bf16*)(ws + WS_QA), *KVR = (bf16*)(ws + WS_KVR), *CQ = (bf16*)(ws + WS_CQ), *CKVR = (bf16*)(ws + WS_CKVR), *HYR = (bf16*)(ws + WS_HYR);
-    bf16 *UT = (bf16*)(ws + WS_UT), *CKVALL = (bf16*)(ws + WS_CKVALL), *KPEALL = (bf16*)(ws + WS_KPEALL), *KA = (bf16*)(ws + WS_KA), *VTA = (bf16*)(ws + WS_VTA);
+    GAS bf16 *QA = (GAS bf16*)(ws + WS_QA), *KVR = (GAS bf16*)(ws + WS_KVR), *CQ = (GAS bf16*)(ws + WS_CQ), *CKVR = (GAS bf16*)(ws + WS_CKVR), *HYR = (GAS bf16*)(ws + WS_HYR);
+    GAS bf16 *UT = (GAS bf16*)(ws + WS_UT), *CKVALL = (GAS bf16*)(ws + WS_CKVALL), *KPEALL = (GAS bf16*)(ws + WS_KPEALL), *KA = (GAS bf16*)(ws + WS_KA), *VTA = (GAS bf16*)(ws + WS_VTA);
+    GAS float* outp = (GAS float*)a.out;
     for (int i = gt; i < 4 * 256 * 128; i += NGT) { const int b = i >> 15, p = (i >> 7) & 255, kvh = (i >> 6) & 1, d = i & 63;
         const size_t s = ((size_t)(b * 2 + l) * 256 + p) * 128 + kvh * 64 + d;
         KA[KA_LAT + ((b * 2 + kvh) * 2304 + p) * 64 + d] = (bf16)f2bf(a.in[2][s]);
@@ -430,13 +445,13 @@
         CKVALL[(size_t)(TCTX + b * 2304 + p) * 256 + j] = (bf16)f2bf(a.in[4][((size_t)(b * 2 + l) * 256 + p) * 256 + j]); }
     for (int i = gt; i < 4 * 256 * 32; i += NGT) { const int b = i >> 13, p = (i >> 5) & 255, j = i & 31;
         KPEALL[(size_t)(TCTX + b * 2304 + p) * 32 + j] = (bf16)f2bf(a.in[5][((size_t)(b * 2 + l) * 256 + p) * 32 + j]); }
-    const float *gq = a.in[13] + l * 64, *gk = a.in[14] + l * 64, *gcq = a.in[15] + l * 384, *gkv = a.in[16] + l * 256;
+    const GAS float *gq = (const GAS float*)(a.in[13] + l * 64), *gk = (const GAS float*)(a.in[14] + l * 64), *gcq = (const GAS float*)(a.in[15] + l * 384), *gkv = (const GAS float*)(a.in[16] + l * 256);
     for (int row = gw; row < TT; row += NGW) {
         const bool lat = row >= TCTX;
         const int b = lat ? (row - TCTX) >> 11 : row >> 8, t = lat ? (row - TCTX) & 2047 : row & 255;
         const float grow = (float)(t >> 6), gcol = (float)(t & 63);
         const int keyrow = lat ? TCTX + b * 2304 + 256 + t : row;
-        { v4u w = *(const v4u*)(QA + (size_t)row * 512 + 8 * lane);
+        { v4u w = *(const GAS v4u*)(QA + (size_t)row * 512 + 8 * lane);
           float x[8] = {bflo(w.x), bfhi(w.x), bflo(w.y), bfhi(w.y), bflo(w.z), bfhi(w.z), bflo(w.w), bfhi(w.w)};
           float ss = 0.f;
 #pragma unroll
@@ -448,8 +463,8 @@
           if (lat) {
 #pragma unroll
               for (int k = 0; k < 4; ++k) { const int i = 4 * (lane & 7) + k; const float inv = __builtin_amdgcn_exp2f(-(float)(i & 15) * (L2_10000 / 16.f)); rope2(x[2 * k], x[2 * k + 1], (i < 16 ? grow : gcol) * inv); } }
-          *(v4u*)(QA + (size_t)row * 512 + 8 * lane) = (v4u){pk2(x[0], x[1]), pk2(x[2], x[3]), pk2(x[4], x[5]), pk2(x[6], x[7])}; }
-        { const v2u w = *(const v2u*)(KVR + (size_t)row * 256 + 4 * lane);
+          *(GAS v4u*)(QA + (size_t)row * 512 + 8 * lane) = (v4u){pk2(x[0], x[1]), pk2(x[2], x[3]), pk2(x[4], x[5]), pk2(x[6], x[7])}; }
+        { const v2u w = *(const GAS v2u*)(KVR + (size_t)row * 256 + 4 * lane);
           float x[4] = {bflo(w.x), bfhi(w.x), bflo(w.y), bfhi(w.y)};
           float ss = (x[0] * x[0] + x[1] * x[1]) + (x[2] * x[2] + x[3] * x[3]);
           ss += __shfl_xor(ss, 1); ss += __shfl_xor(ss, 2); ss += __shfl_xor(ss, 4); ss += __shfl_xor(ss, 8);
@@ -458,21 +473,21 @@
               const float rs = rsqrtf(ss * (1.f / 64.f) + EPSN);
 #pragma unroll
               for (int j = 0; j < 4; ++j) x[j] = x[j] * rs * gk[d0 + j];
-              if (!lat) { *(f32x4*)(a.out + OUT_K + ((size_t)(b * 2 + l) * 256 + t) * 128 + kvh * 64 + d0) = (f32x4){x[0], x[1], x[2], x[3]};
-                  *(v2u*)(KA + ((size_t)(b * 2 + kvh) * 256 + t) * 64 + d0) = (v2u){pk2(x[0], x[1]), pk2(x[2], x[3])}; }
+              if (!lat) { *(GAS f32x4*)(outp + OUT_K + ((size_t)(b * 2 + l) * 256 + t) * 128 + kvh * 64 + d0) = (f32x4){x[0], x[1], x[2], x[3]};
+                  *(GAS v2u*)(KA + ((size_t)(b * 2 + kvh) * 256 + t) * 64 + d0) = (v2u){pk2(x[0], x[1]), pk2(x[2], x[3])}; }
               else {
 #pragma unroll
                   for (int k = 0; k < 2; ++k) { const int i = 2 * (lane & 15) + k; const float inv = __builtin_amdgcn_exp2f(-(float)(i & 15) * (L2_10000 / 16.f)); rope2(x[2 * k], x[2 * k + 1], (i < 16 ? grow : gcol) * inv); }
-                  *(v2u*)(KA + KA_LAT + ((size_t)(b * 2 + kvh) * 2304 + 256 + t) * 64 + d0) = (v2u){pk2(x[0], x[1]), pk2(x[2], x[3])}; }
+                  *(GAS v2u*)(KA + KA_LAT + ((size_t)(b * 2 + kvh) * 2304 + 256 + t) * 64 + d0) = (v2u){pk2(x[0], x[1]), pk2(x[2], x[3])}; }
           } else {
-              if (!lat) { *(f32x4*)(a.out + OUT_V + ((size_t)(b * 2 + l) * 256 + t) * 128 + kvh * 64 + d0) = (f32x4){x[0], x[1], x[2], x[3]};
+              if (!lat) { *(GAS f32x4*)(outp + OUT_V + ((size_t)(b * 2 + l) * 256 + t) * 128 + kvh * 64 + d0) = (f32x4){x[0], x[1], x[2], x[3]};
 #pragma unroll
                   for (int j = 0; j < 4; ++j) VTA[((size_t)(b * 2 + kvh) * 64 + d0 + j) * 256 + t] = (bf16)f2bf(x[j]); }
               else {
 #pragma unroll
                   for (int j = 0; j < 4; ++j) VTA[KA_LAT + ((size_t)(b * 2 + kvh) * 64 + d0 + j) * 2304 + 256 + t] = (bf16)f2bf(x[j]); }
           } }
-        { unsigned* p = (unsigned*)(CQ + (size_t)row * 512 + 6 * lane);
+        { GAS unsigned* p = (GAS unsigned*)(CQ + (size_t)row * 512 + 6 * lane);
           const unsigned w0 = p[0], w1 = p[1], w2 = p[2];
           float x[6] = {bflo(w0), bfhi(w0), bflo(w1), bfhi(w1), bflo(w2), bfhi(w2)};
           float ss = 0.f;
@@ -482,30 +497,30 @@
 #pragma unroll
           for (int j = 0; j < 6; ++j) x[j] = x[j] * rs * gcq[6 * lane + j];
           p[0] = pk2(x[0], x[1]); p[1] = pk2(x[2], x[3]); p[2] = pk2(x[4], x[5]);
-          if (lane < 16) { const unsigned w = *(const unsigned*)(CQ + (size_t)row * 512 + 384 + 2 * lane); float y0 = bflo(w), y1 = bfhi(w);
-              if (!lat) { a.out[OUT_KPE + ((size_t)(b * 2 + l) * 256 + t) * 32 + 2 * lane] = y0; a.out[OUT_KPE + ((size_t)(b * 2 + l) * 256 + t) * 32 + 2 * lane + 1] = y1; }
+          if (lane < 16) { const unsigned w = *(const GAS unsigned*)(CQ + (size_t)row * 512 + 384 + 2 * lane); float y0 = bflo(w), y1 = bfhi(w);
+              if (!lat) { outp[OUT_KPE + ((size_t)(b * 2 + l) * 256 + t) * 32 + 2 * lane] = y0; outp[OUT_KPE + ((size_t)(b * 2 + l) * 256 + t) * 32 + 2 * lane + 1] = y1; }
               else { const float inv = __builtin_amdgcn_exp2f(-(float)(lane & 7) * (L2_10000 / 8.f)); rope2(y0, y1, (lane < 8 ? grow : gcol) * inv); }
-              *(unsigned*)(KPEALL + (size_t)keyrow * 32 + 2 * lane) = pk2(y0, y1); } }
-        { const v2u w = *(const v2u*)(CKVR + (size_t)row * 256 + 4 * lane);
+              *(GAS unsigned*)(KPEALL + (size_t)keyrow * 32 + 2 * lane) = pk2(y0, y1); } }
+        { const v2u w = *(const GAS v2u*)(CKVR + (size_t)row * 256 + 4 * lane);
           float x[4] = {bflo(w.x), bfhi(w.x), bflo(w.y), bfhi(w.y)};
           const float ss = (x[0] * x[0] + x[1] * x[1]) + (x[2] * x[2] + x[3] * x[3]);
           const float rs = rsqrtf(wave_sum(ss) * (1.f / 256.f) + EPSN);
 #pragma unroll
           for (int j = 0; j < 4; ++j) x[j] = x[j] * rs * gkv[4 * lane + j];
-          if (!lat) *(f32x4*)(a.out + OUT_CKV + ((size_t)(b * 2 + l) * 256 + t) * 256 + 4 * lane) = (f32x4){x[0], x[1], x[2], x[3]};
-          *(v2u*)(CKVALL + (size_t)keyrow * 256 + 4 * lane) = (v2u){pk2(x[0], x[1]), pk2(x[2], x[3])}; }
+          if (!lat) *(GAS f32x4*)(outp + OUT_CKV + ((size_t)(b * 2 + l) * 256 + t) * 256 + 4 * lane) = (f32x4){x[0], x[1], x[2], x[3]};
+          *(GAS v2u*)(CKVALL + (size_t)keyrow * 256 + 4 * lane) = (v2u){pk2(x[0], x[1]), pk2(x[2], x[3])}; }
     }
     LAS float* tile = (LAS float*)lds;
-    const float *sw = a.in[19] + (size_t)l * 3 * 1536, *sb = a.in[20] + (size_t)l * 1536;
+    const GAS float *sw = (const GAS float*)(a.in[19] + (size_t)l * 3 * 1536), *sb = (const GAS float*)(a.in[20] + (size_t)l * 1536);
     for (int it = bid; it < 192 * 24; it += G) {
         const int tb = it / 24, cb = it % 24, row0 = tb * 64;
         const bool lat = row0 >= TCTX; const int L = lat ? 2048 : 256;
         const int b = lat ? (row0 - TCTX) >> 11 : row0 >> 8, t0 = lat ? (row0 - TCTX) & 2047 : row0 & 255;
-        { const int rr = tid >> 3, c8 = tid & 7; const v4u w = *(const v4u*)(HYR + (size_t)(row0 + rr) * 1536 + cb * 64 + 8 * c8);
+        { const int rr = tid >> 3, c8 = tid & 7; const v4u w = *(const GAS v4u*)(HYR + (size_t)(row0 + rr) * 1536 + cb * 64 + 8 * c8);
           LAS float* tp = tile + (rr + 1) * 65 + 8 * c8;
           tp[0] = bflo(w.x); tp[1] = bfhi(w.x); tp[2] = bflo(w.y); tp[3] = bfhi(w.y); tp[4] = bflo(w.z); tp[5] = bfhi(w.z); tp[6] = bflo(w.w); tp[7] = bfhi(w.w); }
         if (tid < 16) { const int which = tid >> 3, c8 = tid & 7; const bool ok = which ? (t0 + 64 < L) : (t0 > 0); const int rsrc = which ? row0 + 64 : row0 - 1;
-          v4u w = (v4u){0u, 0u, 0u, 0u}; if (ok) w = *(const v4u*)(HYR + (size_t)rsrc * 1536 + cb * 64 + 8 * c8);
+          v4u w = (v4u){0u, 0u, 0u, 0u}; if (ok) w = *(const GAS v4u*)(HYR + (size_t)rsrc * 1536 + cb * 64 + 8 * c8);
           LAS float* tp = tile + (which ? 65 : 0) * 65 + 8 * c8;
           tp[0] = bflo(w.x); tp[1] = bfhi(w.x); tp[2] = bflo(w.y); tp[3] = bfhi(w.y); tp[4] = bflo(w.z); tp[5] = bfhi(w.z); tp[6] = bflo(w.w); tp[7] = bfhi(w.w); }
         __syncthreads();
@@ -514,41 +529,41 @@
 #pragma unroll
           for (int k = 0; k < 8; ++k) { const int tr = 8 * tc + k; u[k] = w0 * tile[tr * 65 + c] + w1 * tile[(tr + 1) * 65 + c] + w2 * tile[(tr + 2) * 65 + c] + bb; }
           const size_t base = lat ? (size_t)UT_LAT + ((size_t)b * 1536 + cg_) * 2048 : ((size_t)b * 1536 + cg_) * 256;
-          *(v4u*)(UT + base + t0 + 8 * tc) = (v4u){pk2(u[0], u[1]), pk2(u[2], u[3]), pk2(u[4], u[5]), pk2(u[6], u[7])}; }
+          *(GAS v4u*)(UT + base + t0 + 8 * tc) = (v4u){pk2(u[0], u[1]), pk2(u[2], u[3]), pk2(u[4], u[5]), pk2(u[6], u[7])}; }
         __syncthreads();
     }
 }
 
 __device__ __forceinline__ void ffnconv_phase(const Args& a, int l, int gt, int NGT) {
-    const bf16* U = (const bf16*)(a.ws + WS_U); bf16* ACT = (bf16*)(a.ws + WS_ACT);
-    const float *cw = a.in[31] + (size_t)l * 3 * 5632, *cb = a.in[32] + (size_t)l * 5632;
-    for (int idx = gt; idx < 768 * 352; idx += NGT) {
-        const int tb = idx / 352, ch = idx % 352, row0 = tb * 16, c0 = ch * 8;
+    const GAS bf16* U = (const GAS bf16*)(a.ws + WS_U); GAS bf16* ACT = (GAS bf16*)(a.ws + WS_ACT);
+    const GAS float *cw = (const GAS float*)(a.in[31] + (size_t)l * 3 * 5632), *cb = (const GAS float*)(a.in[32] + (size_t)l * 5632);
+#pragma unroll 1
+    for (int idx = gt; idx < 1536 * 352; idx += NGT) {
+        const int tb = idx / 352, ch = idx % 352, row0 = tb * 8, c0 = ch * 8;
         const bool lat = row0 >= TCTX; const int t0 = lat ? (row0 - TCTX) & 2047 : row0 & 255, L = lat ? 2048 : 256;
-        float pa[8], ca[8], pg[8], cg2[8];
-        { v4u w = (v4u){0u, 0u, 0u, 0u}, w2 = w;
-          if (t0 > 0) { w = *(const v4u*)(U + (size_t)(row0 - 1) * 5632 + c0); w2 = *(const v4u*)(U + (size_t)(row0 - 1) * 5632 + 2816 + c0); }
-          pa[0] = bflo(w.x); pa[1] = bfhi(w.x); pa[2] = bflo(w.y); pa[3] = bfhi(w.y); pa[4] = bflo(w.z); pa[5] = bfhi(w.z); pa[6] = bflo(w.w); pa[7] = bfhi(w.w);
-          pg[0] = bflo(w2.x); pg[1] = bfhi(w2.x); pg[2] = bflo(w2.y); pg[3] = bfhi(w2.y); pg[4] = bflo(w2.z); pg[5] = bfhi(w2.z); pg[6] = bflo(w2.w); pg[7] = bfhi(w2.w);
-          w = *(const v4u*)(U + (size_t)row0 * 5632 + c0); w2 = *(const v4u*)(U + (size_t)row0 * 5632 + 2816 + c0);
-          ca[0] = bflo(w.x); ca[1] = bfhi(w.x); ca[2] = bflo(w.y); ca[3] = bfhi(w.y); ca[4] = bflo(w.z); ca[5] = bfhi(w.z); ca[6] = bflo(w.w); ca[7] = bfhi(w.w);
-          cg2[0] = bflo(w2.x); cg2[1] = bfhi(w2.x); cg2[2] = bflo(w2.y); cg2[3] = bfhi(w2.y); cg2[4] = bflo(w2.z); cg2[5] = bfhi(w2.z); cg2[6] = bflo(w2.w); cg2[7] = bfhi(w2.w); }
-        for (int i = 0; i < 16; ++i) {
-            float na[8], ng[8];
-            v4u w = (v4u){0u, 0u, 0u, 0u}, w2 = w;
-            if (t0 + i + 1 < L) { w = *(const v4u*)(U + (size_t)(row0 + i + 1) * 5632 + c0); w2 = *(const v4u*)(U + (size_t)(row0 + i + 1) * 5632 + 2816 + c0); }
-            na[0] = bflo(w.x); na[1] = bfhi(w.x); na[2] = bflo(w.y); na[3] = bfhi(w.y); na[4] = bflo(w.z); na[5] = bfhi(w.z); na[6] = bflo(w.w); na[7] = bfhi(w.w);
-            ng[0] = bflo(w2.x); ng[1] = bfhi(w2.x); ng[2] = bflo(w2.y); ng[3] = bfhi(w2.y); ng[4] = bflo(w2.z); ng[5] = bfhi(w2.z); ng[6] = bflo(w2.w); ng[7] = bfhi(w2.w);
+        v4u ra[10], rg[10];
+#pragma unroll
+        for (int i = 0; i < 10; ++i) { const int t = t0 + i - 1; const bool ok = (t >= 0) && (t < L); const size_t rr = (size_t)(row0 + (ok ? i - 1 : 0)) * 5632 + c0;
+            ra[i] = *(const GAS v4u*)(U + rr); rg[i] = *(const GAS v4u*)(U + rr + 2816);
+            if (!ok) { ra[i] = (v4u){0u, 0u, 0u, 0u}; rg[i] = (v4u){0u, 0u, 0u, 0u}; } }
+        float wa[3][8], wg[3][8], ba[8], bg[8];
+#pragma unroll
+        for (int j = 0; j < 8; ++j) { ba[j] = cb[c0 + j]; bg[j] = cb[2816 + c0 + j];
+#pragma unroll
+            for (int k = 0; k < 3; ++k) { wa[k][j] = cw[k * 5632 + c0 + j]; wg[k][j] = cw[k * 5632 + 2816 + c0 + j]; } }
+#pragma unroll
+        for (int i = 0; i < 8; ++i) {
             float o[8];
 #pragma unroll
-            for (int j = 0; j < 8; ++j) {
-                const float av = cw[c0 + j] * pa[j] + cw[5632 + c0 + j] * ca[j] + cw[2 * 5632 + c0 + j] * na[j] + cb[c0 + j];
-                const float gv = cw[2816 + c0 + j] * pg[j] + cw[5632 + 2816 + c0 + j] * cg2[j] + cw[2 * 5632 + 2816 + c0 + j] * ng[j] + cb[2816 + c0 + j];
-                o[j] = gv / (1.f + __expf(-gv)) * av; pa[j] = ca[j]; ca[j] = na[j]; pg[j] = cg2[j]; cg2[j] = ng[j]; }
-            *(v4u*)(ACT + (size_t)(row0 + i) * 2816 + c0) = (v4u){pk2(o[0], o[1]), pk2(o[2], o[3]), pk2(o[4], o[5]), pk2(o[6], o[7])};
-        }
-    }
-}
+            for (int j2 = 0; j2 < 4; ++j2) {
+                const unsigned a0 = ra[i][j2], a1 = ra[i + 1][j2], a2 = ra[i + 2][j2], g0 = rg[i][j2], g1 = rg[i + 1][j2], g2 = rg[i + 2][j2];
+                { const int j = 2 * j2; const float av = wa[0][j] * bflo(a0) + wa[1][j] * bflo(a1) + wa[2][j] * bflo(a2) + ba[j], gv = wg[0][j] * bflo(g0) + wg[1][j] * bflo(g1) + wg[2][j] * bflo(g2) + bg[j]; o[j] = gv / (1.f + __expf(-gv)) * av; }
+                { const int j = 2 * j2 + 1; const float av = wa[0][j] * bfhi(a0) + wa[1][j] * bfhi(a1) + wa[2][j] * bfhi(a2) + ba[j], gv = wg[0][j] * bfhi(g0) + wg[1][j] * bfhi(g1) + wg[2][j] * bfhi(g2) + bg[j]; o[j] = gv / (1.f + __expf(-gv)) * av; } }
+            *(GAS v4u*)(ACT + (size_t)(row0 + i) * 2816 + c0) = (v4u){pk2(o[0], o[1]), pk2(o[2], o[3]), pk2(o[4], o[5]), pk2(o[6], o[7])};
+        }
+    }
+}
+__device__ __forceinline__ unsigned cvtpk(float lo, float hi) { unsigned r; asm("v_cvt_pk_bf16_f32 %0, %1, %2" : "=v"(r) : "v"(lo), "v"(hi)); return r; }
 template <int DK>
 __device__ __forceinline__ void attn_unit(LAS unsigned char* lds, int tid, const bf16* Qp, int qpitch, const bf16* Kp, int kpitch, const bf16* Kpe, const bf16* Vt, size_t vpitch,
                                           int nkeys, bf16* Op, int opitch, float sl2, bool rope, int pos0) {
@@ -558,7 +573,7 @@
     bf16x8 qf[NS];
     { const bf16* qrow = Qp + (size_t)(wave * 32 + r) * qpitch;
 #pragma unroll
-      for (int s = 0; s < NS; ++s) qf[s] = *(const bf16x8*)(qrow + 16 * s + 8 * h);
+      for (int s = 0; s < NS; ++s) qf[s] = *(const GAS bf16x8*)(qrow + 16 * s + 8 * h);
       if (DK == 96 && rope) { const int t = pos0 + wave * 32 + r; const float grow = (float)(t >> 6), gcol = (float)(t & 63);
 #pragma unroll
           for (int sp = 0; sp < 2; ++sp) { bf16x8 v = qf[NS - 2 + sp];
@@ -574,8 +589,8 @@
     float mrun = -__builtin_inff(), lrun = 0.f;
     v4u rk, rv, rp = (v4u){0u, 0u, 0u, 0u};
     const int ntile = nkeys >> 6;
-#define ATT_LOAD(kt) do { const int key0 = (kt) * 64; rk = *(const v4u*)(Kp + (size_t)(key0 + kkey) * kpitch + 8 * kch); rv = *(const v4u*)(Vt + (size_t)kkey * vpitch + key0 + 8 * kch); \
-        if (DK == 96 && tid < 256) rp = *(const v4u*)(Kpe + (size_t)(key0 + pkey) * 32 + 8 * pch); } while (0)
+#define ATT_LOAD(kt) do { const int key0 = (kt) * 64; rk = *(const GAS v4u*)(Kp + (size_t)(key0 + kkey) * kpitch + 8 * kch); rv = *(const GAS v4u*)(Vt + (size_t)kkey * vpitch + key0 + 8 * kch); \
+        if (DK == 96 && tid < 256) rp = *(const GAS v4u*)(Kpe + (size_t)(key0 + pkey) * 32 + 8 * pch); } while (0)
 #define ATT_WRITE(buf) do { *(LAS v4u*)(lds + (buf) * 13312 + kkey * 208 + kch * 16) = rk; *(LAS v4u*)(lds + 26624 + (buf) * 9216 + kkey * 144 + kch * 16) = rv; \
         if (DK == 96 && tid < 256) *(LAS v4u*)(lds + (buf) * 13312 + pkey * 208 + 128 + pch * 16) = rp; } while (0)
     ATT_LOAD(0); ATT_WRITE(0); __syncthreads();
@@ -607,9 +622,9 @@
         for (int sub = 0; sub < 2; ++sub) {
 #pragma unroll
             for (int s2 = 0; s2 < 2; ++s2) {
-                bf16x8 pb;
-#pragma unroll
-                for (int e = 0; e < 8; ++e) pb[e] = (short)f2bf(sub == 0 ? s0[8 * s2 + e] : s1[8 * s2 + e]);
+                const v4u pw = (sub == 0) ? (v4u){cvtpk(s0[8 * s2], s0[8 * s2 + 1]), cvtpk(s0[8 * s2 + 2], s0[8 * s2 + 3]), cvtpk(s0[8 * s2 + 4], s0[8 * s2 + 5]), cvtpk(s0[8 * s2 + 6], s0[8 * s2 + 7])}
+                                          : (v4u){cvtpk(s1[8 * s2], s1[8 * s2 + 1]), cvtpk(s1[8 * s2 + 2], s1[8 * s2 + 3]), cvtpk(s1[8 * s2 + 4], s1[8 * s2 + 5]), cvtpk(s1[8 * s2 + 6], s1[8 * s2 + 7])};
+                const bf16x8 pb = __builtin_bit_cast(bf16x8, pw);
                 const int kofs = (32 * sub + 16 * s2 + 4 * h) * 2;
 #pragma unroll
                 for (int slab = 0; slab < 2; ++slab) {
@@ -626,8 +641,8 @@
     bf16* orow = Op + (size_t)(wave * 32 + r) * opitch;
 #pragma unroll
     for (int g4 = 0; g4 < 4; ++g4) {
-        *(v2u*)(orow + 8 * g4 + 4 * h) = (v2u){pk2(o0[4 * g4] * inv, o0[4 * g4 + 1] * inv), pk2(o0[4 * g4 + 2] * inv, o0[4 * g4 + 3] * inv)};
-        *(v2u*)(orow + 32 + 8 * g4 + 4 * h) = (v2u){pk2(o1[4 * g4] * inv, o1[4 * g4 + 1] * inv), pk2(o1[4 * g4 + 2] * inv, o1[4 * g4 + 3] * inv)}; }
+        *(GAS v2u*)(orow + 8 * g4 + 4 * h) = (v2u){pk2(o0[4 * g4] * inv, o0[4 * g4 + 1] * inv), pk2(o0[4 * g4 + 2] * inv, o0[4 * g4 + 3] * inv)};
+        *(GAS v2u*)(orow + 32 + 8 * g4 + 4 * h) = (v2u){pk2(o1[4 * g4] * inv, o1[4 * g4 + 1] * inv), pk2(o1[4 * g4 + 2] * inv, o1[4 * g4 + 3] * inv)}; }
 }
 
 template <bool LAT>
@@ -636,22 +651,25 @@
     asm volatile("" : "+v"(tid));
     const int lane = tid & 63, wave = tid >> 6, r = lane & 31, h = lane >> 5;
     const bf16* UT = (const bf16*)(a.ws + WS_UT) + (LAT ? UT_LAT : 0);
-    bf16* OC = (bf16*)(a.ws + WS_OC);
+    GAS bf16* OC = (GAS bf16*)(a.ws + WS_OC);
     const float* HID = (const float*)(a.ws + WS_HID) + ((size_t)l * 2304 + (LAT ? 256 : 0)) * 64;
     LAS bf16* U = (LAS bf16*)lds; LAS bf16* X = (LAS bf16*)(lds + 16384); LAS float* FT = (LAS float*)(lds + 32768); LAS unsigned char* GC = lds + 65536;
     LAS float* W3 = (LAS float*)(lds + 131200); LAS float* RED = (LAS float*)(lds + 132224);
     for (int q = tid; q < NB * L / 8; q += 512) { const int b = q / (L / 8), off = (q % (L / 8)) * 8;
-        *(LAS v4u*)(U + b * L + off) = *(const v4u*)(UT + ((size_t)b * 1536 + c) * L + off);
-        *(LAS v4u*)(X + b * L + off) = *(const v4u*)(UT + ((size_t)b * 1536 + 512 + c) * L + off); }
+        *(LAS v4u*)(U + b * L + off) = *(const GAS v4u*)(UT + ((size_t)b * 1536 + c) * L + off);
+        *(LAS v4u*)(X + b * L + off) = *(const GAS v4u*)(UT + ((size_t)b * 1536 + 512 + c) * L + off); }
     if (tid < 256) { const int j = tid >> 2, k = tid & 3; W3[k * 64 + j] = a.in[25][((size_t)l * 64 + j) * 2048 + (k >> 1) * 1024 + (k & 1) * 512 + c]; }
     __syncthreads();
+#if defined(PROBE_HY) && PROBE_HY == 1
+    for (int rep = 0; rep < 2; ++rep)
+#endif
     { const float dmin = -15.350567286626973f, dmax = -3.0701134573253945f;
       const float delta = fabsf(dmin + (float)c * ((dmax - dmin) / 511.f));
       float p0 = 0.f, p1 = 0.f;
       for (int t = tid; t < L; t += 512) {
           float s[4] = {0.f, 0.f, 0.f, 0.f};
 #pragma unroll 4
-          for (int j4 = 0; j4 < 16; ++j4) { const f32x4 hv = *(const f32x4*)(HID + (size_t)t * 64 + 4 * j4);
+          for (int j4 = 0; j4 < 16; ++j4) { const f32x4 hv = *(const GAS f32x4*)(HID + (size_t)t * 64 + 4 * j4);
 #pragma unroll
               for (int k = 0; k < 4; ++k) s[k] += hv.x * W3[k * 64 + 4 * j4] + hv.y * W3[k * 64 + 4 * j4 + 1] + hv.z * W3[k * 64 + 4 * j4 + 2] + hv.w * W3[k * 64 + 4 * j4 + 3]; }
           const float win = __expf(-((float)t / (float)(L - 1)) * delta);
@@ -670,24 +688,48 @@
 #pragma unroll
         for (int w = 0; w < 8; ++w) l1s += RED[2 * w + n];
         const float invl1 = 1.f / (l1s + EPSN);
-        for (int e = tid; e < 8 * NCH * 8; e += 512) { const int k = e / (NCH * 8), y = (e >> 3) % NCH, j = e & 7; const int m = L - (8 * y + k + j);
-            float v = 0.f; if (m >= 0 && m < L) v = FT[n * L + m]; else if (m < 0 && m > -L) v = FT[(2 + n) * L - m];
-            *(LAS bf16*)(GC + (k * 513 + y) * 16 + 2 * j) = (bf16)f2bf(v * invl1); }
+#if defined(PROBE_HY) && PROBE_HY == 4
+        for (int rep = 0; rep < 2; ++rep)
+#endif
+        for (int q = tid; q < 8 * NCH; q += 512) { const int k = q & 7, y = q >> 3, m0 = L - (8 * y + k);
+            float v[8];
+#pragma unroll
+            for (int j = 0; j < 8; ++j) { const int m = m0 - j; float t = 0.f; if (m >= 0 && m < L) t = FT[n * L + m]; else if (m < 0 && m > -L) t = FT[(2 + n) * L - m]; v[j] = t * invl1; }
+            *(LAS v4u*)(GC + (k * 513 + y) * 16) = (v4u){cvtpk(v[0], v[1]), cvtpk(v[2], v[3]), cvtpk(v[4], v[5]), cvtpk(v[6], v[7])}; }
         __syncthreads();
-        f32x16 acc;
-#pragma unroll
-        for (int i = 0; i < 16; ++i) acc[i] = 0.f;
+        f32x16 acc, acc1;
+#if defined(PROBE_HY) && PROBE_HY == 3
+        for (int rep = 0; rep < 2; ++rep) {
+#endif
+#pragma unroll
+        for (int i = 0; i < 16; ++i) { acc[i] = 0.f; acc1[i] = 0.f; }
         if (wave < NW) {
             const int lam_lo = 2 * a_lo - (NE - 1), lam_hi = 2 * a_hi;
-            for (int lam = lam_lo; lam <= lam_hi; ++lam) {
-                const int xs = 8 * h - r - 16 * lam + L;
-                const bf16x8 af = *(const LAS bf16x8*)(GC + ((xs & 7) * 513 + (xs >> 3)) * 16);
-                const int e = 2 * ca - lam;
-                bf16x8 bfr = (bf16x8){0, 0, 0, 0, 0, 0, 0, 0};
-                if (e >= 0 && e < NE) bfr = *(const LAS bf16x8*)(U + cbat * L + 16 * e + 8 * h);
-                acc = __builtin_amdgcn_mfma_f32_32x32x16_bf16(af, bfr, acc, 0, 0, 0);
+            const int xs0 = 8 * h - r + L;
+            const LAS unsigned char* ap = GC + ((xs0 & 7) * 513 + (xs0 >> 3) - 2 * lam_lo) * 16;
+            const LAS unsigned char* bp = (const LAS unsigned char*)(U + cbat * L + 8 * h);
+            int e = 2 * ca - lam_lo;
+            const bf16x8 zero8 = (bf16x8){0, 0, 0, 0, 0, 0, 0, 0};
+            bf16x8 a0 = *(const LAS bf16x8*)ap, b0 = (e >= 0 && e < NE) ? *(const LAS bf16x8*)(bp + 32 * e) : zero8;
+            bf16x8 a1 = *(const LAS bf16x8*)(ap - 32), b1 = (e - 1 >= 0 && e - 1 < NE) ? *(const LAS bf16x8*)(bp + 32 * (e - 1)) : zero8;
+            for (int lam = lam_lo; lam <= lam_hi; lam += 2) {
+                ap -= 64; e -= 2;
+                const bool more = lam + 2 <= lam_hi;
+                const LAS unsigned char* apn = more ? ap : ap + 64;
+                const bf16x8 na0 = *(const LAS bf16x8*)apn, na1 = *(const LAS bf16x8*)(apn - 32);
+                const bf16x8 nb0 = (more && e >= 0 && e < NE) ? *(const LAS bf16x8*)(bp + 32 * e) : zero8;
+                const bf16x8 nb1 = (more && e - 1 >= 0 && e - 1 < NE) ? *(const LAS bf16x8*)(bp + 32 * (e - 1)) : zero8;
+                acc = __builtin_amdgcn_mfma_f32_32x32x16_bf16(a0, b0, acc, 0, 0, 0);
+                acc1 = __builtin_amdgcn_mfma_f32_32x32x16_bf16(a1, b1, acc1, 0, 0, 0);
+                a0 = na0; a1 = na1; b0 = nb0; b1 = nb1;
             }
-        }
+#pragma unroll
+            for (int i = 0; i < 16; ++i) acc[i] += acc1[i];
+        }
+#if defined(PROBE_HY) && PROBE_HY == 3
+        asm volatile("" :: "v"(acc[0]), "v"(acc[5]));
+        }
+#endif
         const float bias = a.in[27][((size_t)l * 2 + n) * 512 + c];
         float z[16];
         if (wave < NW) {
@@ -704,8 +746,11 @@
 #pragma unroll
                 for (int g4 = 0; g4 < 4; ++g4) *(LAS v2u*)(U + cbat * L + 32 * ca + 8 * g4 + 4 * h) = (v2u){pk2(z[4 * g4], z[4 * g4 + 1]), pk2(z[4 * g4 + 2], z[4 * g4 + 3])}; }
             for (int q = tid; q < NB * L / 8; q += 512) { const int b = q / (L / 8), off = (q % (L / 8)) * 8;
-                *(LAS v4u*)(X + b * L + off) = *(const v4u*)(UT + ((size_t)b * 1536 + 1024 + c) * L + off); }
+                *(LAS v4u*)(X + b * L + off) = *(const GAS v4u*)(UT + ((size_t)b * 1536 + 1024 + c) * L + off); }
         } else if (wave < NW) {
+#if defined(PROBE_HY) && PROBE_HY == 2
+            for (int rep = 0; rep < 2; ++rep)
+#endif
 #pragma unroll
             for (int g4 = 0; g4 < 4; ++g4)
 #pragma unroll
@@ -723,17 +768,27 @@
     extern __shared__ __attribute__((aligned(16))) unsigned char lds_raw[];
     LAS unsigned char* lds = (LAS unsigned char*)lds_raw;
     cg::grid_group grid = cg::this_grid();
-    const int G = gridDim.x, bid = blockIdx.x, NGW = G * 8, NGT = G * 512;
+    const int bid = blockIdx.x;
     using pg8::Gemm; using pg8::StaticOrder;
     const int ph_lo = a.ph_lo, ph_hi = a.ph_hi;
     volatile LAS unsigned* MISC = (volatile LAS unsigned*)(lds + LDS_BYTES - 64);
     if (threadIdx.x < 16) MISC[threadIdx.x] = 0u;
     __syncthreads();
+    if (ph_hi > NPHASE) { __syncthreads(); grid.sync(); }
     XcdBarrier bar = xcd_barrier_post((unsigned*)(a.ws + WS_BAR + (size_t)a.li * BAR_REGION), MISC);
 #pragma unroll 1
     for (int ph = ph_lo; ph < ph_hi; ++ph) {
         int tid = threadIdx.x; asm volatile("" : "+v"(tid));
+        int G = gridDim.x; asm volatile("" : "+s"(G)); const int NGW = G * 8, NGT = G * 512;
         unsigned char* ws = a.ws; asm volatile("" : "+s"(ws));
+#if defined(__HIP_DEVICE_COMPILE__)
+#define ASSUME_GLOBAL(p) __builtin_assume(!__builtin_amdgcn_is_shared((const void*)(p)) && !__builtin_amdgcn_is_private((const void*)(p)))
+#else
+#define ASSUME_GLOBAL(p) ((void)0)
+#endif
+        ASSUME_GLOBAL(ws); ASSUME_GLOBAL(a.ws); ASSUME_GLOBAL(a.out);
+#pragma unroll
+        for (int i = 0; i < 35; ++i) ASSUME_GLOBAL(a.in[i]);
         const int lane = tid & 63, wave = __builtin_amdgcn_readfirstlane(tid >> 6), gw = bid * 8 + wave, gt = bid * 512 + tid;
         const int l = (ph >= 1 && ph < 23) ? (ph - 1) / 11 : 0, sub = (ph >= 1 && ph < 23) ? (ph - 1) % 11 : -1;
         float* mod = (float*)(ws + WS_MOD) + (size_t)l * 5 * 6144;
@@ -761,15 +816,17 @@
             const bf16 *KNB = (const bf16*)(ws + WS_KNB), *VTB = (const bf16*)(ws + WS_VTB), *KPE = (const bf16*)(ws + WS_KPEALL);
             bf16 *OA = (bf16*)(ws + WS_OA), *OB = (bf16*)(ws + WS_OB);
             const float slA = 0.125f * 1.4426950408889634f, slB = 0.10206207261596575f * 1.4426950408889634f;
+            const int sel = a.pad;
             for (int it = bid; it < 1792; it += G) {
+                { const bool is_hy = (it >= 512 && it < 1024) || it >= 1280; if ((sel == 1 && is_hy) || (sel == 2 && !is_hy)) continue; }
                 if (it < 256 || (it >= 1024 && it < 1152)) {
-                    const bool lat = it < 256; const int u = lat ? it : it - 1024;
+                    const bool lat = it < 256; const int u = lat ? (G == 256 ? ((bid & 7) * 4 + (bid >> 6)) * 8 + ((bid >> 3) & 7) : it) : it - 1024;
                     const int b = lat ? u >> 6 : u >> 3, hh = lat ? (u >> 3) & 7 : u & 7, qb = lat ? u & 7 : 0;
                     const int row0 = lat ? TCTX + b * 2048 + qb * 256 : b * 256, key0 = lat ? TCTX + b * 2304 : b * 256;
                     attn_unit<96>(lds, tid, QB + (size_t)row0 * 768 + hh * 96, 768, KNB + (size_t)key0 * 512 + hh * 64, 512, KPE + (size_t)key0 * 32, VTB + (size_t)(hh * 64) * NKEYROWS + key0, NKEYROWS,
                                   lat ? 2304 : 256, OB + (size_t)row0 * 512 + hh * 64, 512, slB, lat, qb * 256);
                 } else if (it < 512 || (it >= 1152 && it < 1280)) {
-                    const bool lat = it < 512; const int u = lat ? it - 256 : it - 1152;
+                    const bool lat = it < 512; const int u = lat ? (G == 256 ? ((bid & 7) * 4 + (bid >> 6)) * 8 + ((bid >> 3) & 7) : it - 256) : it - 1152;
                     const int b = lat ? u >> 6 : u >> 3, hh = lat ? (u >> 3) & 7 : u & 7, qb = lat ? u & 7 : 0, kvh = hh >> 2;
                     const int row0 = lat ? TCTX + b * 2048 + qb * 256 : b * 256, nk = lat ? 2304 : 256;
                     const size_t kbase = lat ? (size_t)KA_LAT + (size_t)(b * 2 + kvh) * 2304 * 64 : (size_t)(b * 2 + kvh) * 256 * 64;
@@ -807,7 +864,7 @@
 #ifdef EXTRA_SYNCS
         for (int q = 0; q < EXTRA_SYNCS; ++q) { __syncthreads(); grid.sync(); }
 #endif
-        if (ph + 1 < ph_hi) { if (ph == ph_lo) { __syncthreads(); grid.sync(); } else xcd_barrier(bar); }
+        if (ph + 1 < ph_hi) xcd_barrier(bar);
     }
 }
 
@@ -833,8 +890,11 @@
         if (e != hipSuccess) { fprintf(stderr, "launch %d failed: %s\n", p, hipGetErrorString(e)); break; } }
 #else
 #if defined(PROBE_SUB)
+#ifndef PROBE_SEL
+#define PROBE_SEL 0
+#endif
     { const int k0 = 1 + PROBE_SUB, k1 = 12 + PROBE_SUB; const int cuts[6][2] = {{0, k0 + 1}, {k0, k0 + 1}, {k0 + 1, k1 + 1}, {k1, k1 + 1}, {k1 + 1, NPHASE}, {0, 0}};
-      for (int c = 0; c < 5; ++c) { a.ph_lo = cuts[c][0]; a.ph_hi = cuts[c][1]; a.li = c; if (a.ph_lo >= a.ph_hi) continue; void* args[] = {&a};
+      for (int c = 0; c < 5; ++c) { a.ph_lo = cuts[c][0]; a.ph_hi = cuts[c][1]; a.li = c; a.pad = (c == 1 || c == 3) ? PROBE_SEL : 0; if (a.ph_lo >= a.ph_hi) continue; void* args[] = {&a};
           hipError_t e = hipLaunchCooperativeKernel((const void*)mega_fwd, dim3(grid), dim3(512), args, LDS_BYTES, stream);
           if (e != hipSuccess) { fprintf(stderr, "cooperative launch failed: %s\n", hipGetErrorString(e)); break; } } }
 #elif defined(PROBE_CUTS)
```

Result: faster. 2.261 ms (-7.8%).
